# Performance work log

Measured on AMD Instinct MI355X. Metric: run time of the kernel, lower is better.

The kernel has to match this reference:

```python
"""Hybrid diffusion / flow-matching trunk over latent tokens with an un-noised context prefix.

Interleaved layers: layer i uses token mixer (i mod 2):
  0 -> multi-scale pooling mixer (PoolFormer style, centred windows 2/4/8/16 on 4 channel groups)
  1 -> windowed grouped-query attention (+-128 tokens) with per-head sink logits, 2-D axial rotary,
       latent queries also read all context keys in the same softmax.
Every layer is followed by a dense SwiGLU channel mixer. Each sub-layer is adaLN-modulated
(shift/scale/gate from SiLU(c) for latent tokens, SiLU(c_ctx) for context tokens) and wrapped in
sandwich RMSNorm (pre-norm and post-norm; the post-norm output, gated, is added to the residual).

Inputs:  x (BATCH, SEQ, D_MODEL), c (BATCH, D_MODEL), ctx (BATCH, CTX_LEN, D_MODEL), c_ctx (D_MODEL,),
         plus per-layer weights.
Output:  latent stream (BATCH, SEQ, D_MODEL).
"""
import jax, jax.numpy as jnp
from jax import lax

D_MODEL = 2048
BATCH = 16
SEQ = 2048
DEPTH = 4

GRID_W = 64
CTX_LEN = 256
N_MIXERS = 2
N_POOL_LAYERS = (DEPTH + N_MIXERS - 1) // N_MIXERS
N_ATTN_LAYERS = DEPTH // N_MIXERS
POOL_WINDOWS = (2, 4, 8, 16)
N_POOL_GROUPS = len(POOL_WINDOWS)
POOL_GROUP_DIM = D_MODEL // N_POOL_GROUPS
HEAD_DIM = 64
N_HEADS = D_MODEL // HEAD_DIM
N_KV_HEADS = N_HEADS // 8
GQA_GROUP = N_HEADS // N_KV_HEADS
ATTN_DIM = N_HEADS * HEAD_DIM
KV_DIM = N_KV_HEADS * HEAD_DIM
WINDOW = 128
Q_BLOCK = 128
KEY_SPAN = Q_BLOCK + 2 * WINDOW
AXIS_ROPE_DIM = HEAD_DIM // 2
ROPE_BASE = 10000.0
D_FF = -(-8 * D_MODEL // (3 * 256)) * 256
RMS_EPS = 1e-6
NEG_INF = -1e30


def rms_norm(x, g):
    xf = x.astype(jnp.float32)
    y = xf * lax.rsqrt(jnp.mean(xf * xf, axis=-1, keepdims=True) + RMS_EPS)
    return (y * g.astype(jnp.float32)).astype(x.dtype)


def modulate(x, shift, scale):
    return x * (1 + scale) + shift


def axial_rope_tables(L):
    rows_n = L // GRID_W
    row = jnp.repeat(jnp.arange(rows_n), GRID_W).astype(jnp.float32)
    col = jnp.tile(jnp.arange(GRID_W), rows_n).astype(jnp.float32)
    inv = 1.0 / (ROPE_BASE ** (jnp.arange(0, AXIS_ROPE_DIM, 2, dtype=jnp.float32) / AXIS_ROPE_DIM))
    ang_r = row[:, None] * inv[None, :]
    ang_c = col[:, None] * inv[None, :]
    ang = jnp.concatenate([ang_r, ang_r, ang_c, ang_c], axis=-1)
    return jnp.cos(ang), jnp.sin(ang)


def _rotate_half(x):
    x1, x2 = jnp.split(x, 2, axis=-1)
    return jnp.concatenate([-x2, x1], axis=-1)


def apply_axial_rope(x, cos, sin):
    L = x.shape[1]
    bshape = (L,) + (1,) * (x.ndim - 3) + (HEAD_DIM,)
    xf = x.astype(jnp.float32)
    rot = jnp.concatenate([_rotate_half(xf[..., :AXIS_ROPE_DIM]), _rotate_half(xf[..., AXIS_ROPE_DIM:])], axis=-1)
    return (xf * cos.reshape(bshape) + rot * sin.reshape(bshape)).astype(x.dtype)


def multiscale_pool_mixer(h, w_pool, pool_scale):
    B, L, _ = h.shape
    hf = h.astype(jnp.float32)
    cs = jnp.concatenate([jnp.zeros((B, 1, D_MODEL), jnp.float32), jnp.cumsum(hf, axis=1)], axis=1)
    t = jnp.arange(L)
    parts = []
    for g, w in enumerate(POOL_WINDOWS):
        lo = jnp.clip(t - w // 2, 0, L)
        hi = jnp.clip(t + w // 2, 0, L)
        sl = slice(g * POOL_GROUP_DIM, (g + 1) * POOL_GROUP_DIM)
        csg = cs[..., sl]
        mean = (csg[:, hi] - csg[:, lo]) / (hi - lo).astype(jnp.float32)[None, :, None]
        parts.append(mean - hf[..., sl])
    p = jnp.stack(parts, axis=2)
    y = jnp.einsum('blgc,gcd->blgd', p, w_pool.astype(jnp.float32)).reshape(B, L, D_MODEL)
    return (y * pool_scale.astype(jnp.float32)).astype(h.dtype)


def _split_qkv(t, w_qkv):
    B, n, _ = t.shape
    qkv = t @ w_qkv
    q = qkv[..., :ATTN_DIM].reshape(B, n, N_KV_HEADS, GQA_GROUP, HEAD_DIM)
    k = qkv[..., ATTN_DIM:ATTN_DIM + KV_DIM].reshape(B, n, N_KV_HEADS, HEAD_DIM)
    v = qkv[..., ATTN_DIM + KV_DIM:].reshape(B, n, N_KV_HEADS, HEAD_DIM)
    return q, k, v


def windowed_gqa_mixer(h, hc, w_qkv, w_o, sinks, cos, sin, with_ctx_out):
    B, L, _ = h.shape
    Lc = hc.shape[1]
    scale = HEAD_DIM ** -0.5
    q, k, v = _split_qkv(h, w_qkv)
    qc, kc, vc = _split_qkv(hc, w_qkv)
    q = apply_axial_rope(q, cos, sin) * scale
    k = apply_axial_rope(k, cos, sin)
    qc = qc * scale
    pad = ((0, 0), (WINDOW, WINDOW), (0, 0), (0, 0))
    kp = jnp.pad(k, pad)
    vp = jnp.pad(v, pad)
    sink = sinks.astype(jnp.float32).reshape(1, N_KV_HEADS, GQA_GROUP, 1, 1)

    def attend_block(b):
        start = b * Q_BLOCK
        qb = lax.dynamic_slice_in_dim(q, start, Q_BLOCK, axis=1)
        kb = lax.dynamic_slice_in_dim(kp, start, KEY_SPAN, axis=1)
        vb = lax.dynamic_slice_in_dim(vp, start, KEY_SPAN, axis=1)
        s_loc = jnp.einsum('bqhgd,bkhd->bhgqk', qb, kb, preferred_element_type=jnp.float32)
        qpos = start + jnp.arange(Q_BLOCK)
        kpos = start - WINDOW + jnp.arange(KEY_SPAN)
        valid = (jnp.abs(qpos[:, None] - kpos[None, :]) <= WINDOW) & (kpos >= 0)[None, :] & (kpos < L)[None, :]
        s_loc = jnp.where(valid, s_loc, NEG_INF)
        s_ctx = jnp.einsum('bqhgd,bkhd->bhgqk', qb, kc, preferred_element_type=jnp.float32)
        s_snk = jnp.broadcast_to(sink, s_loc.shape[:-1] + (1,))
        p = jax.nn.softmax(jnp.concatenate([s_loc, s_ctx, s_snk], axis=-1), axis=-1)
        o = (jnp.einsum('bhgqk,bkhd->bqhgd', p[..., :KEY_SPAN].astype(v.dtype), vb)
             + jnp.einsum('bhgqk,bkhd->bqhgd', p[..., KEY_SPAN:KEY_SPAN + Lc].astype(v.dtype), vc))
        return o

    o = lax.map(attend_block, jnp.arange(L // Q_BLOCK))
    o = jnp.moveaxis(o, 0, 1).reshape(B, L, ATTN_DIM)
    y = o @ w_o
    if not with_ctx_out:
        return y, None
    s = jnp.einsum('bqhgd,bkhd->bhgqk', qc, kc, preferred_element_type=jnp.float32)
    s_snk = jnp.broadcast_to(sink, s.shape[:-1] + (1,))
    p = jax.nn.softmax(jnp.concatenate([s, s_snk], axis=-1), axis=-1)
    oc = jnp.einsum('bhgqk,bkhd->bqhgd', p[..., :Lc].astype(vc.dtype), vc).reshape(B, Lc, ATTN_DIM)
    return y, oc @ w_o


def swiglu(h, w_gate_up, w_down):
    gu = h @ w_gate_up
    return (jax.nn.silu(gu[..., :D_FF]) * gu[..., D_FF:]) @ w_down


def setup_inputs(seed: int = 0) -> dict:
    key = jax.random.key(seed)
    ks = jax.random.split(key, 17)
    nrm = jax.random.normal
    f32 = jnp.float32
    return {
        'x': nrm(ks[0], (BATCH, SEQ, D_MODEL), f32),
        'c': nrm(ks[1], (BATCH, D_MODEL), f32),
        'ctx': nrm(ks[2], (BATCH, CTX_LEN, D_MODEL), f32),
        'c_ctx': nrm(ks[3], (D_MODEL,), f32),
        'w_ada': nrm(ks[4], (DEPTH, D_MODEL, 6 * D_MODEL), f32) * (0.5 * D_MODEL ** -0.5),
        'b_ada': 0.02 * nrm(ks[5], (DEPTH, 6 * D_MODEL), f32),
        'norm_pre_mix': 1.0 + 0.05 * nrm(ks[6], (DEPTH, D_MODEL), f32),
        'norm_post_mix': 1.0 + 0.05 * nrm(ks[7], (DEPTH, D_MODEL), f32),
        'norm_pre_ffn': 1.0 + 0.05 * nrm(ks[8], (DEPTH, D_MODEL), f32),
        'norm_post_ffn': 1.0 + 0.05 * nrm(ks[9], (DEPTH, D_MODEL), f32),
        'w_pool': nrm(ks[10], (N_POOL_LAYERS, N_POOL_GROUPS, POOL_GROUP_DIM, POOL_GROUP_DIM), f32) * POOL_GROUP_DIM ** -0.5,
        'pool_scale': 1.0 + 0.05 * nrm(ks[11], (N_POOL_LAYERS, D_MODEL), f32),
        'w_qkv': nrm(ks[12], (N_ATTN_LAYERS, D_MODEL, ATTN_DIM + 2 * KV_DIM), f32) * D_MODEL ** -0.5,
        'w_o': nrm(ks[13], (N_ATTN_LAYERS, ATTN_DIM, D_MODEL), f32) * ATTN_DIM ** -0.5,
        'attn_sinks': 0.5 * nrm(ks[14], (N_ATTN_LAYERS, N_HEADS), f32),
        'w_gate_up': nrm(ks[15], (DEPTH, D_MODEL, 2 * D_FF), f32) * D_MODEL ** -0.5,
        'w_down': nrm(ks[16], (DEPTH, D_FF, D_MODEL), f32) * D_FF ** -0.5,
    }


def reference(x, c, ctx, c_ctx, w_ada, b_ada, norm_pre_mix, norm_post_mix, norm_pre_ffn, norm_post_ffn,
              w_pool, pool_scale, w_qkv, w_o, attn_sinks, w_gate_up, w_down):
    L = x.shape[1]
    cos, sin = axial_rope_tables(L)
    silu_c = jax.nn.silu(c)
    silu_cc = jax.nn.silu(c_ctx)
    for i in range(DEPTH):
        last = i == DEPTH - 1
        ada = silu_c @ w_ada[i] + b_ada[i]
        sh1, sc1, g1, sh2, sc2, g2 = jnp.split(ada[:, None, :], 6, axis=-1)
        ada_c = silu_cc @ w_ada[i] + b_ada[i]
        csh1, csc1, cg1, csh2, csc2, cg2 = jnp.split(ada_c, 6, axis=-1)

        h = modulate(rms_norm(x, norm_pre_mix[i]), sh1, sc1)
        hc = modulate(rms_norm(ctx, norm_pre_mix[i]), csh1, csc1)
        j = i // N_MIXERS
        if i % N_MIXERS == 0:
            y = multiscale_pool_mixer(h, w_pool[j], pool_scale[j])
            yc = None if last else multiscale_pool_mixer(hc, w_pool[j], pool_scale[j])
        else:
            y, yc = windowed_gqa_mixer(h, hc, w_qkv[j], w_o[j], attn_sinks[j], cos, sin, not last)
        x = x + g1 * rms_norm(y, norm_post_mix[i])
        if not last:
            ctx = ctx + cg1 * rms_norm(yc, norm_post_mix[i])

        h = modulate(rms_norm(x, norm_pre_ffn[i]), sh2, sc2)
        x = x + g2 * rms_norm(swiglu(h, w_gate_up[i], w_down[i]), norm_post_ffn[i])
        if not last:
            hc = modulate(rms_norm(ctx, norm_pre_ffn[i]), csh2, csc2)
            ctx = ctx + cg2 * rms_norm(swiglu(hc, w_gate_up[i], w_down[i]), norm_post_ffn[i])
    return x
```

## Files before the change

kernel.hip:

```cpp
#include <hip/hip_runtime.h>
#include <cstdio>
#include <cstdint>

#ifndef WGM_GU
#define WGM_GU 8
#endif
#ifndef WGM_PL
#define WGM_PL 2
#endif
#ifndef WGM_QKV
#define WGM_QKV 8
#endif
#ifndef FILL_STOP
#define FILL_STOP 16u
#endif
#ifndef SWI_SP2
#define SWI_SP2 true
#endif
#ifndef SWI_ALIGN
#define SWI_ALIGN true
#endif

#define GAS __attribute__((address_space(1)))
#define LAS __attribute__((address_space(3)))
namespace pg8 {
#define PG8_LAS __attribute__((address_space(3)))
typedef unsigned short bf16_t;
typedef short bf16x8 __attribute__((ext_vector_type(8)));
typedef float f32x4 __attribute__((ext_vector_type(4)));
typedef float f32x2 __attribute__((ext_vector_type(2)));
typedef unsigned u32x4 __attribute__((ext_vector_type(4)));
typedef unsigned u32x2 __attribute__((ext_vector_type(2)));
typedef __bf16 bf16x2_t __attribute__((ext_vector_type(2)));
constexpr int BM = 256, BK = 64, HALF = 128, HTB = HALF * BK * 2  , STAGE_BYTES = 8 * HTB, NXCD = 8;

__host__ __device__ __forceinline__ int lds_byte(int r, int c) { const int st = (r >> 4) * 2 + (c >> 5), rr = r & 15, cc = c & 31, ob = rr * 64 + cc * 2; return st * 1024 + (ob ^ (((ob >> 9) & 1) << 5)); }
__host__ __device__ __forceinline__ void stage_rc(int b, int& R, int& C) { const int st = b / 1024, sb = b % 1024, swz = sb ^ (((sb >> 9) & 1) << 5); R = (st >> 1) * 16 + swz / 64; C = (st & 1) * 32 + (swz % 64) / 2; }
__host__ __device__ __forceinline__ int perm32(int rho) { const int n = rho >> 4, i = rho & 15; return 8 * (i >> 2) + 4 * n + (i & 3); }

struct Unit { int pm, pn; };
struct Gemm { const GAS bf16_t* A; const GAS bf16_t* Bt; int M, N, K, lda, ldb, agrp, agst; };

struct StaticOrder {
    static constexpr bool DYN = false;
    int nM, nN, nwg, G, c, WGM, rev;
    __host__ __device__ void init(int M, int N, int G_, int c_, int wgm = 4) { nM = M / BM; nN = N / BM; nwg = nM * nN; G = G_; c = c_; WGM = wgm; rev = 0; }
    __host__ __device__ bool next(int i, Unit& u) const {
        const long L = (long)i * G + c; if (L >= nwg) return false;
        int wgid = (int)L; { const int q = nwg / NXCD, r = nwg % NXCD, xcd = wgid % NXCD, cnt = xcd < r ? q + 1 : q; int off = wgid / NXCD; if (rev) off = cnt - 1 - off;
            wgid = (xcd < r ? xcd * (q + 1) : r * (q + 1) + (xcd - r) * q) + off; }
        const int nig = WGM * nN, gid = wgid / nig, fm = gid * WGM, gsz = (nM - fm) < WGM ? (nM - fm) : WGM;
        u.pm = fm + ((wgid % nig) % gsz); u.pn = (wgid % nig) / gsz; return true;
    }
};

struct DynOrder {
    static constexpr bool DYN = true;
    int nM, nN, nwg, G, c, WGM; GAS unsigned* heads; PG8_LAS volatile int* slot;
    __device__ void init(int M, int N, int G_, int c_, int wgm, GAS unsigned* h, PG8_LAS volatile int* sl) { nM = M / BM; nN = N / BM; nwg = nM * nN; G = G_; c = c_; WGM = wgm; heads = h; slot = sl; }
    __device__ void chunk(int x, int& base, int& cnt) const { const int q = nwg / NXCD, r = nwg % NXCD; cnt = x < r ? q + 1 : q; base = x < r ? x * (q + 1) : r * (q + 1) + (x - r) * q; }
    __device__ int dealt(int x) const { return (2 * G - x + NXCD - 1) / NXCD; }
    __device__ void map(int wgid, Unit& u) const {
        const int nig = WGM * nN, gid = wgid / nig, fm = gid * WGM, gsz = (nM - fm) < WGM ? (nM - fm) : WGM;
        u.pm = fm + ((wgid % nig) % gsz); u.pn = (wgid % nig) / gsz; }
    __device__ bool next(int i, Unit& u) const {
        const long L = (long)i * G + c; if (L >= nwg) return false;
        int base, cnt; chunk((int)(L % NXCD), base, cnt); map(base + (int)(L / NXCD), u); return true; }
    __device__ unsigned issue(int tid, int hq) const {
        unsigned v = 0u;
        if (tid < NXCD) v = __hip_atomic_fetch_add(heads + ((hq + tid) & (NXCD - 1)) * 64, tid == 0 ? 1u : 0u, __ATOMIC_RELAXED, __HIP_MEMORY_SCOPE_AGENT);
        return v; }
    __device__ bool resolve(int tid, unsigned pend, int& hq, Unit& u) const {
        if (tid < 64) {
            int w = -1, qs = hq;
#pragma unroll 1
            for (int k = 0; k < NXCD; ++k) {
                const int q = (hq + k) & (NXCD - 1); int base, cnt; chunk(q, base, cnt);
                unsigned t = (unsigned)__builtin_amdgcn_readlane((int)pend, k);
                int off = dealt(q) + (int)t;
                if (off >= cnt) continue;
                if (k > 0) { unsigned tt = 0u; if (tid == 0) tt = __hip_atomic_fetch_add(heads + q * 64, 1u, __ATOMIC_RELAXED, __HIP_MEMORY_SCOPE_AGENT);
                    t = (unsigned)__builtin_amdgcn_readfirstlane((int)tt); off = dealt(q) + (int)t; if (off >= cnt) continue; }
                w = base + off; qs = q; break;
            }
            if (tid == 0) { slot[0] = w; slot[1] = qs; }
        }
        asm volatile("s_waitcnt lgkmcnt(0)" ::: "memory"); __builtin_amdgcn_s_barrier();
        const int w = __builtin_amdgcn_readfirstlane(slot[0]); hq = __builtin_amdgcn_readfirstlane(slot[1]);
        if (w < 0) return false;
        map(w, u); return true; }
};

__device__ __forceinline__ unsigned cvtpk(float lo, float hi) { f32x2 v = {lo, hi}; bf16x2_t b = __builtin_convertvector(v, bf16x2_t); return __builtin_bit_cast(unsigned, b); }


struct EpiPlain {
    static constexpr bool PERM = true;
    GAS bf16_t* O; int ldc; const GAS float* cscale;
    __device__ __forceinline__ void operator()(const f32x4 (&acc)[2][2][4][2], const Unit& u, int wr, int wc, int fr, int fq) const {
        const int row0 = u.pm * BM + wr * 64 + fr, col0 = u.pn * BM + wc * 32 + 8 * fq;
        f32x4 sv[2][2];
#pragma unroll
        for (int bj = 0; bj < 2; ++bj)
#pragma unroll
            for (int n = 0; n < 2; ++n) sv[bj][n] = cscale ? *(const GAS f32x4*)(cscale + col0 + bj * HALF + 4 * n) : (f32x4){1.f, 1.f, 1.f, 1.f};
#pragma unroll
        for (int ai = 0; ai < 2; ++ai)
#pragma unroll
            for (int m = 0; m < 4; ++m) { GAS bf16_t* rowp = O + (size_t)(row0 + ai * HALF + m * 16) * ldc + col0;
#pragma unroll
                for (int bj = 0; bj < 2; ++bj) { const f32x4 v0 = acc[ai][bj][m][0] * sv[bj][0], v1 = acc[ai][bj][m][1] * sv[bj][1];
                    u32x4 w; w.x = cvtpk(v0[0], v0[1]); w.y = cvtpk(v0[2], v0[3]); w.z = cvtpk(v1[0], v1[1]); w.w = cvtpk(v1[2], v1[3]);
                    *(GAS u32x4*)(rowp + bj * HALF) = w; } }
    }
};
__device__ __forceinline__ float silu_mul(float g, float u) { return g * u * __builtin_amdgcn_rcpf(1.0f + __builtin_amdgcn_exp2f(-1.4426950408889634f * g)); }
struct EpiSwiGLU {
    static constexpr bool PERM = true;
    GAS bf16_t* O; int ldc;
    __device__ __forceinline__ void operator()(const f32x4 (&acc)[2][2][4][2], const Unit& u, int wr, int wc, int fr, int fq) const {
        const int row0 = u.pm * BM + wr * 64 + fr, col0 = u.pn * HALF + wc * 32 + 8 * fq;
#pragma unroll
        for (int ai = 0; ai < 2; ++ai)
#pragma unroll
            for (int m = 0; m < 4; ++m) { GAS bf16_t* rowp = O + (size_t)(row0 + ai * HALF + m * 16) * ldc + col0;
                const f32x4 g0 = acc[ai][0][m][0], g1 = acc[ai][0][m][1], u0 = acc[ai][1][m][0], u1 = acc[ai][1][m][1];
                u32x4 w; w.x = cvtpk(silu_mul(g0[0], u0[0]), silu_mul(g0[1], u0[1])); w.y = cvtpk(silu_mul(g0[2], u0[2]), silu_mul(g0[3], u0[3]));
                w.z = cvtpk(silu_mul(g1[0], u1[0]), silu_mul(g1[1], u1[1])); w.w = cvtpk(silu_mul(g1[2], u1[2]), silu_mul(g1[3], u1[3]));
                __builtin_nontemporal_store(w, (GAS u32x4*)rowp); }
    }
};
struct EpiQKV {
    static constexpr bool PERM = false;
    GAS bf16_t* Q; GAS bf16_t* Kb; GAS bf16_t* Vb; const GAS float* tab; int nlat, vld;
    __device__ __forceinline__ void operator()(const f32x4 (&acc)[2][2][4][2], const Unit& u, int wr, int wc, int fr, int fq) const {
        const int row0 = u.pm * BM + wr * 64 + fr;
        if (u.pn == 9) {
#pragma unroll
            for (int ai = 0; ai < 2; ++ai)
#pragma unroll
                for (int m = 0; m < 4; ++m) { const int row = row0 + ai * HALF + m * 16;
#pragma unroll
                    for (int bj = 0; bj < 2; ++bj)
#pragma unroll
                        for (int n = 0; n < 2; ++n) { const f32x4 v = acc[ai][bj][m][n]; const unsigned w0 = cvtpk(v[0], v[1]), w1 = cvtpk(v[2], v[3]);
                            GAS bf16_t* p = Vb + ((size_t)((2 * bj + (wc >> 1)) * vld + (row >> 6)) * 64 + (32 * (wc & 1) + 16 * n + 4 * fq)) * 64 + (row & 63);
                            p[0] = (bf16_t)(w0 & 0xffffu); p[64] = (bf16_t)(w0 >> 16); p[128] = (bf16_t)(w1 & 0xffffu); p[192] = (bf16_t)(w1 >> 16); } }
            return;
        }
        const bool isq = u.pn < 8; const float sc = isq ? 0.125f * 1.4426950408889634f : 1.0f;   const bool lat = u.pm * BM < nlat;
        GAS bf16_t* base = isq ? Q + (size_t)u.pn * BM : Kb; const int ldc = isq ? 2048 : 256; const int col0 = wc * 32 + 8 * fq;
#pragma unroll
        for (int ai = 0; ai < 2; ++ai)
#pragma unroll
            for (int m = 0; m < 4; ++m) { const int row = row0 + ai * HALF + m * 16; GAS bf16_t* rowp = base + (size_t)row * ldc + col0;
                f32x4 cs0 = {1.f, 0.f, 1.f, 0.f}, cs1 = {1.f, 0.f, 1.f, 0.f};
                if (lat) { const int t = row & 2047, pos = (wc & 1) ? (t & 63) : (t >> 6); const GAS f32x4* tp = (const GAS f32x4*)(tab + (size_t)(pos * 16 + 4 * fq) * 2); cs0 = tp[0]; cs1 = tp[1]; }
#pragma unroll
                for (int bj = 0; bj < 2; ++bj) { const f32x4 x1 = acc[ai][bj][m][0] * sc, x2 = acc[ai][bj][m][1] * sc;
                    const float a0 = x1[0] * cs0[0] - x2[0] * cs0[1], a1 = x1[1] * cs0[2] - x2[1] * cs0[3], a2 = x1[2] * cs1[0] - x2[2] * cs1[1], a3 = x1[3] * cs1[2] - x2[3] * cs1[3];
                    const float b0 = x2[0] * cs0[0] + x1[0] * cs0[1], b1 = x2[1] * cs0[2] + x1[1] * cs0[3], b2 = x2[2] * cs1[0] + x1[2] * cs1[1], b3 = x2[3] * cs1[2] + x1[3] * cs1[3];
                    u32x4 w; w.x = cvtpk(a0, a1); w.y = cvtpk(a2, a3); w.z = cvtpk(b0, b1); w.w = cvtpk(b2, b3);
                    *(GAS u32x4*)(rowp + bj * HALF) = w; } }
    }
};

template <class Epi, class Sched, bool ALIGN_EPI = true, bool SP2 = true>
__device__ __forceinline__ void gemm_phase(PG8_LAS unsigned char* lds, const int tid, const Gemm g, const Sched& S, const Epi& E) {
    const int wid = __builtin_amdgcn_readfirstlane(tid >> 6), lane = tid & 63, wr = wid >> 2, wc = wid & 3, fr = lane & 15, fq = lane >> 4;
    const int K = g.K, nt = K / BK;
    unsigned voffA[2], voffB[2];
#pragma unroll
    for (int i = 0; i < 2; ++i) { int R, C; stage_rc(tid * 16 + i * 8192, R, C); const int Rb = Epi::PERM ? ((R & ~31) + perm32(R & 31)) : R;
        voffA[i] = (unsigned)(R * g.lda + C) * 2u; voffB[i] = (unsigned)(Rb * g.ldb + C) * 2u; }
    const size_t kstep = (size_t)(BK * 2);
    const size_t hstepA = (size_t)HALF * g.lda * 2, hstepB = (size_t)HALF * g.ldb * 2;
    const size_t tstepA = 2 * hstepA, tstepB = 2 * hstepB;
    const unsigned ldsw = (unsigned)wid * 1024u;
    const int aoff = lds_byte(wr * 64 + fr, fq * 8), boff = lds_byte(wc * 32 + fr, fq * 8);
#define PG8_SA(b, h) (((b) * 2 + (h)) * HTB)
#define PG8_SB(b, h) ((4 + (b) * 2 + (h)) * HTB)
#define PG8_STAGE(bufoff, gbase, voff) do { _Pragma("unroll") for (int _i = 0; _i < 2; ++_i) \
        __builtin_amdgcn_global_load_lds((const GAS unsigned*)((const GAS char*)(gbase) + (voff)[_i]), (PG8_LAS unsigned*)(lds + (bufoff) + ldsw + _i * 8192), 16, 0, 0); } while (0)
#define PG8_LDA(dst, b, h) do { _Pragma("unroll") for (int m = 0; m < 4; ++m) _Pragma("unroll") for (int k = 0; k < 2; ++k) dst[m][k] = *(const PG8_LAS bf16x8*)(lds + PG8_SA(b, h) + aoff + m * 2048 + k * 1024); } while (0)
#define PG8_LDB(dst, b, h) do { _Pragma("unroll") for (int n = 0; n < 2; ++n) _Pragma("unroll") for (int k = 0; k < 2; ++k) dst[n][k] = *(const PG8_LAS bf16x8*)(lds + PG8_SB(b, h) + boff + n * 2048 + k * 1024); } while (0)
#define PG8_MMA(ai, bj, At, Bt) do { __builtin_amdgcn_s_setprio(1); _Pragma("unroll") for (int m = 0; m < 4; ++m) _Pragma("unroll") for (int n = 0; n < 2; ++n) _Pragma("unroll") for (int k = 0; k < 2; ++k) \
        acc[ai][bj][m][n] = __builtin_amdgcn_mfma_f32_16x16x32_bf16(Bt[n][k], At[m][k], acc[ai][bj][m][n], 0, 0, 0); __builtin_amdgcn_s_setprio(0); } while (0)
#define PG8_WAIT_V(n) asm volatile("s_waitcnt vmcnt(" #n ")" ::: "memory")
#define PG8_WAIT_L(n) asm volatile("s_waitcnt lgkmcnt(" #n ")" ::: "memory")
#define PG8_BAR __builtin_amdgcn_s_barrier()
#define PG8_SCHED __builtin_amdgcn_sched_barrier(0)
#define PG8_ABASE(u) ((const GAS char*)g.A + (size_t)(u).pm * tstepA + (g.agrp ? (size_t)((u).pn / g.agrp) * (size_t)g.agst * 2 : (size_t)0))
    Unit cur, nxt; int ui = 0;
    if (!S.next(0, cur)) return;
    __builtin_amdgcn_s_waitcnt(0);
    f32x4 acc[2][2][4][2];
#pragma unroll
    for (int a = 0; a < 2; ++a)
#pragma unroll
        for (int b = 0; b < 2; ++b)
#pragma unroll
            for (int m = 0; m < 4; ++m)
#pragma unroll
                for (int n = 0; n < 2; ++n) acc[a][b][m][n] = (f32x4){0.f, 0.f, 0.f, 0.f};
    bf16x8 At[4][2], B0[2][2], B1[2][2];
    const GAS char* cA = PG8_ABASE(cur); const GAS char* cB = (const GAS char*)g.Bt + (size_t)cur.pn * tstepB;
    if constexpr (SP2) {
        PG8_STAGE(PG8_SB(0, 0), cB, voffB); PG8_STAGE(PG8_SB(0, 1), cB + hstepB, voffB); PG8_STAGE(PG8_SA(0, 0), cA, voffA); PG8_STAGE(PG8_SA(0, 1), cA + hstepA, voffA);
        if (wr == 1) PG8_BAR;
        PG8_WAIT_V(2); PG8_BAR;
        PG8_STAGE(PG8_SB(1, 0), cB + kstep, voffB); PG8_STAGE(PG8_SA(1, 0), cA + kstep, voffA); PG8_STAGE(PG8_SB(1, 1), cB + hstepB + kstep, voffB);
        PG8_WAIT_V(6); PG8_BAR;
    } else {
        PG8_STAGE(PG8_SB(0, 0), cB, voffB); PG8_STAGE(PG8_SA(0, 0), cA, voffA); PG8_STAGE(PG8_SB(0, 1), cB + hstepB, voffB); PG8_STAGE(PG8_SA(0, 1), cA + hstepA, voffA);
        if (wr == 1) PG8_BAR;
        PG8_WAIT_V(4); PG8_BAR;
        PG8_STAGE(PG8_SB(1, 0), cB + kstep, voffB); PG8_STAGE(PG8_SA(1, 0), cA + kstep, voffA); PG8_STAGE(PG8_SB(1, 1), cB + hstepB + kstep, voffB);
        PG8_WAIT_V(6); PG8_BAR;
    }
    bool has_next = false; int hq = 0; unsigned pend = 0u; Unit nn;
    if constexpr (Sched::DYN) { has_next = S.next(1, nxt); hq = (int)(__builtin_amdgcn_s_getreg((3 << 11) | 20) & (NXCD - 1)); }
    for (;;) {
        if constexpr (!Sched::DYN) has_next = S.next(ui + 1, nxt);
        const GAS char* nA = has_next ? PG8_ABASE(nxt) : cA; const GAS char* nB = has_next ? (const GAS char*)g.Bt + (size_t)nxt.pn * tstepB : cB;
        for (int t = 0; t < nt; t += 2) {
            const bool last = (t == nt - 2);
            const GAS char* a1 = cA + (size_t)(t + 1) * kstep;
            const GAS char* a2 = last ? nA : cA + (size_t)(t + 2) * kstep; const GAS char* b2 = last ? nB : cB + (size_t)(t + 2) * kstep;
            const GAS char* a3 = a2 + kstep; const GAS char* b3 = b2 + kstep;
            if constexpr (SP2) {
            PG8_LDB(B0, 0, 0); PG8_LDB(B1, 0, 1); PG8_SCHED; PG8_LDA(At, 0, 0); PG8_STAGE(PG8_SA(1, 1), a1 + hstepA, voffA);
            PG8_WAIT_V(8); PG8_WAIT_L(0); PG8_BAR; PG8_MMA(0, 0, At, B0); PG8_MMA(0, 1, At, B1); PG8_BAR; PG8_SCHED;
            PG8_LDA(At, 0, 1); PG8_STAGE(PG8_SB(0, 0), b2, voffB); PG8_STAGE(PG8_SB(0, 1), b2 + hstepB, voffB); PG8_STAGE(PG8_SA(0, 0), a2, voffA);
            PG8_WAIT_V(8); PG8_WAIT_L(0); PG8_BAR; PG8_MMA(1, 0, At, B0); PG8_MMA(1, 1, At, B1); PG8_BAR; PG8_SCHED;
            PG8_LDB(B0, 1, 0); PG8_LDB(B1, 1, 1); PG8_SCHED; PG8_LDA(At, 1, 0); PG8_STAGE(PG8_SA(0, 1), a2 + hstepA, voffA);
            PG8_WAIT_V(8); PG8_WAIT_L(0); PG8_BAR; PG8_MMA(0, 0, At, B0); PG8_MMA(0, 1, At, B1); PG8_BAR; PG8_SCHED;
            PG8_LDA(At, 1, 1); PG8_STAGE(PG8_SB(1, 0), b3, voffB); PG8_STAGE(PG8_SB(1, 1), b3 + hstepB, voffB); PG8_STAGE(PG8_SA(1, 0), a3, voffA);
            PG8_WAIT_V(8); PG8_WAIT_L(0); PG8_BAR; PG8_MMA(1, 0, At, B0); PG8_MMA(1, 1, At, B1); PG8_BAR; PG8_SCHED;
                    } else {
            PG8_LDB(B0, 0, 0); PG8_SCHED; PG8_LDA(At, 0, 0); PG8_STAGE(PG8_SA(1, 1), a1 + hstepA, voffA);
            PG8_WAIT_L(8); PG8_BAR; PG8_WAIT_L(0); PG8_MMA(0, 0, At, B0); PG8_BAR; PG8_SCHED;
            PG8_LDB(B1, 0, 1); PG8_STAGE(PG8_SB(0, 0), b2, voffB);
            PG8_BAR; PG8_WAIT_L(0); PG8_MMA(0, 1, At, B1); PG8_BAR;
            PG8_LDA(At, 0, 1); PG8_STAGE(PG8_SA(0, 0), a2, voffA);
            PG8_BAR; PG8_WAIT_L(0); PG8_MMA(1, 0, At, B0); PG8_BAR; PG8_SCHED;
            PG8_STAGE(PG8_SB(0, 1), b2 + hstepB, voffB);
            PG8_WAIT_V(6); PG8_BAR; PG8_MMA(1, 1, At, B1); PG8_BAR;
            PG8_LDB(B0, 1, 0); PG8_SCHED; PG8_LDA(At, 1, 0); PG8_STAGE(PG8_SA(0, 1), a2 + hstepA, voffA);
            PG8_WAIT_L(8); PG8_BAR; PG8_WAIT_L(0); PG8_MMA(0, 0, At, B0); PG8_BAR; PG8_SCHED;
            PG8_LDB(B1, 1, 1); PG8_STAGE(PG8_SB(1, 0), b3, voffB);
            PG8_BAR; PG8_WAIT_L(0); PG8_MMA(0, 1, At, B1); PG8_BAR;
            PG8_LDA(At, 1, 1); PG8_STAGE(PG8_SA(1, 0), a3, voffA);
            PG8_BAR; PG8_WAIT_L(0); PG8_MMA(1, 0, At, B0); PG8_BAR; PG8_SCHED;
            PG8_STAGE(PG8_SB(1, 1), b3 + hstepB, voffB);
            PG8_WAIT_V(6); PG8_BAR; PG8_MMA(1, 1, At, B1); PG8_BAR;
            }
        }
        if constexpr (ALIGN_EPI) { if (wr == 0) PG8_BAR; }
        if constexpr (Sched::DYN) { if (has_next) pend = S.issue(tid, hq); }
        E(acc, cur, wr, wc, fr, fq);
        if (!has_next) break;
        bool has_nn = false;
        if constexpr (Sched::DYN) has_nn = S.resolve(tid, pend, hq, nn);
#pragma unroll
        for (int a = 0; a < 2; ++a)
#pragma unroll
            for (int b = 0; b < 2; ++b)
#pragma unroll
                for (int m = 0; m < 4; ++m)
#pragma unroll
                    for (int n = 0; n < 2; ++n) acc[a][b][m][n] = (f32x4){0.f, 0.f, 0.f, 0.f};
        cur = nxt; cA = nA; cB = nB; ++ui;
        if constexpr (Sched::DYN) { nxt = nn; has_next = has_nn; }
        if constexpr (ALIGN_EPI) { if (wr == 1) PG8_BAR; }
    }
    PG8_WAIT_V(0);
    if constexpr (!ALIGN_EPI) { if (wr == 0) PG8_BAR; }
    PG8_BAR;
#undef PG8_ABASE
#undef PG8_SA
#undef PG8_SB
#undef PG8_STAGE
#undef PG8_LDA
#undef PG8_LDB
#undef PG8_MMA
#undef PG8_WAIT_V
#undef PG8_WAIT_L
#undef PG8_BAR
#undef PG8_SCHED
}
}

constexpr int NWAVES = 8;
constexpr int D = 2048, NB = 16, SEQ = 2048, CTXL = 256, DEPTH = 4, DFF = 5632, NGU = 2 * DFF, NQKV = 2560, KVD = 256, HD = 64, NHEAD = 32, NKVH = 4;
constexpr int ML = NB * SEQ, MC = NB * CTXL, MT = ML + MC;
constexpr int NADA = 6 * D;
constexpr float RMS_EPS = 1e-6f;

constexpr size_t MiB = 1u << 20;
constexpr size_t WS_CTL = 0, CTL_ZERO_BYTES = 1 * MiB;
constexpr size_t WS_ADA = 1 * MiB;
constexpr size_t WS_ROPE = 5 * MiB;
constexpr size_t WS_Y2 = 6 * MiB;
constexpr size_t WS_XB = 1026 * MiB;
constexpr size_t WS_H = 38 * MiB;
constexpr size_t WS_Y = 182 * MiB;
constexpr size_t WS_ACT = 326 * MiB;
constexpr size_t WS_Q = 326 * MiB, WS_K = 470 * MiB, WS_V = 488 * MiB, WS_O = 506 * MiB, WS_P = 326 * MiB;
constexpr size_t WS_WGU = 722 * MiB, WS_WD = 898 * MiB, WS_WQKV = 986 * MiB, WS_WO = 1006 * MiB, WS_WP = 1022 * MiB, WS_END = 1170 * MiB;
static_assert(WS_ACT + (size_t)MT * DFF * 2 <= WS_WGU && WS_O + (size_t)MT * D * 2 <= WS_WGU && WS_Y + (size_t)MT * D * 2 <= WS_ACT && WS_H + (size_t)MT * D * 2 <= WS_Y, "d_ws map");
static_assert(WS_WGU + (size_t)DEPTH * NGU * D * 2 <= WS_WD && WS_WD + (size_t)DEPTH * D * DFF * 2 <= WS_WQKV && WS_WQKV + (size_t)2 * NQKV * D * 2 <= WS_WO && WS_WO + (size_t)2 * D * D * 2 <= WS_WP && WS_WP + (size_t)2 * D * 512 * 2 <= WS_XB && WS_XB + (size_t)MT * D * 2 <= WS_END, "d_ws weights");
constexpr int CW_BAR = 4096;
constexpr int CW_ADA0 = 32768 + 2048;
constexpr int CW_FA = 32768 + 1024;
constexpr int CW_FQ = 32768;
constexpr int CW_DQ = 65536;

constexpr int LDS_BYTES = 147456;
constexpr int LDSCTL_OFF = LDS_BYTES - 512;
constexpr int MISC_OFF = LDSCTL_OFF + 64;

typedef unsigned short bf16;
typedef unsigned v4u __attribute__((ext_vector_type(4)));
typedef unsigned v2u __attribute__((ext_vector_type(2)));
typedef float f32x4 __attribute__((ext_vector_type(4)));
typedef float f32x16 __attribute__((ext_vector_type(16)));
typedef short bf16x8 __attribute__((ext_vector_type(8)));
typedef short s16x4 __attribute__((ext_vector_type(4)));
typedef GAS unsigned gu32;
typedef GAS float gf32; typedef const GAS float cgf32; typedef GAS bf16 gb16; typedef const GAS bf16 cgb16;
#define RLX_AGENT __ATOMIC_RELAXED, __HIP_MEMORY_SCOPE_AGENT
#define LDS_WAIT() asm volatile("s_waitcnt lgkmcnt(0)" ::: "memory")
using pg8::cvtpk;

#define XB_TMO      128
#define XB_XCNT(j)  (256  + 64 * (j))
#define XB_XSUB(j)  (1280 + 64 * (j))
#define XB_XGEN(j)  (2304 + 64 * (j))
#define XB_TOP      3328
#define XB_TOPGEN   3392
#define XCD_BAR_WORDS 3456
#define XB_SPIN_CAP (1u << 18)

__device__ __forceinline__ unsigned xb_ld(unsigned* p)              { return __hip_atomic_load(p, __ATOMIC_RELAXED, __HIP_MEMORY_SCOPE_AGENT); }
__device__ __forceinline__ unsigned xb_add(unsigned* p, unsigned v) { return __hip_atomic_fetch_add(p, v, __ATOMIC_RELAXED, __HIP_MEMORY_SCOPE_AGENT); }
__device__ __forceinline__ unsigned xb_xcc_id() { return (unsigned)__builtin_amdgcn_s_getreg((3 << 11) | 20) & 0xFu; }
#define XB_SPIN(cond, bar) do { unsigned _sp = 0; while (cond) { __builtin_amdgcn_s_sleep(1); \
    if ((++_sp & 255u) == 0u) { if (xb_ld(&(bar)[XB_TMO])) break; if (_sp > XB_SPIN_CAP) { atomicAdd(&(bar)[XB_TMO], 1u); break; } } } } while (0)

struct XcdBarrier { unsigned* bar; unsigned x; volatile LAS unsigned* st; };

__device__ __forceinline__ XcdBarrier xcd_barrier_post(unsigned* bar, volatile LAS unsigned* st) {
    XcdBarrier b; b.bar = bar; b.x = xb_xcc_id(); b.st = st;
    if (threadIdx.x == 0) (void)xb_add(&bar[XB_XCNT(b.x)], 1u);
    return b;
}
__device__ __forceinline__ void xcd_barrier_complete(unsigned* bar, unsigned x, unsigned& nloc, unsigned& nx) {
    const unsigned G = gridDim.x * gridDim.y * gridDim.z;
    unsigned sum, cnt, mine, sp = 0u;
    for (;;) {
        sum = 0u; cnt = 0u; mine = 0u;
#pragma unroll
        for (unsigned j = 0; j < 16; ++j) { const unsigned c = xb_ld(&bar[XB_XCNT(j)]); sum += c; cnt += (c > 0u) ? 1u : 0u; mine = (j == x) ? c : mine; }
        if (sum == G) break;
        __builtin_amdgcn_s_sleep(1);
        if ((++sp & 255u) == 0u) { if (xb_ld(&bar[XB_TMO])) break; if (sp > XB_SPIN_CAP) { atomicAdd(&bar[XB_TMO], 1u); break; } }
    }
    nloc = mine > 0u ? mine : 1u; nx = cnt > 0u ? cnt : 1u;
}
__device__ __forceinline__ void xcd_barrier(const XcdBarrier& b) {
    asm volatile("s_waitcnt vmcnt(0)" ::: "memory");
    __syncthreads();
    if (threadIdx.x == 0) {
        unsigned* bar = b.bar;
        __builtin_amdgcn_s_waitcnt(0);
        unsigned nloc = b.st[0], nx = b.st[1];
        if (nloc == 0u) { xcd_barrier_complete(bar, b.x, nloc, nx); b.st[0] = nloc; b.st[1] = nx; }
        const unsigned old = xb_add(&bar[XB_XSUB(b.x)], 1u);
        const unsigned gen = old / nloc;
        if (old + 1u == (gen + 1u) * nloc) {
            __builtin_amdgcn_fence(__ATOMIC_RELEASE, "agent");
            asm volatile("s_waitcnt vmcnt(0)" ::: "memory");
            const unsigned og = xb_add(&bar[XB_TOP], 1u);
            const unsigned tg = og / nx;
            if (og + 1u == (tg + 1u) * nx) xb_add(&bar[XB_TOPGEN], 1u);
            else XB_SPIN(xb_ld(&bar[XB_TOPGEN]) == tg, bar);
            __builtin_amdgcn_fence(__ATOMIC_ACQUIRE, "agent");
            xb_add(&bar[XB_XGEN(b.x)], 1u);
            asm volatile("s_waitcnt vmcnt(0)" ::: "memory");
        } else {
            XB_SPIN(xb_ld(&bar[XB_XGEN(b.x)]) == gen, bar);
            __builtin_amdgcn_fence(__ATOMIC_ACQUIRE, "agent");
            asm volatile("s_waitcnt vmcnt(0)" ::: "memory");
        }
    }
    __syncthreads();
}

struct Args { const float* in[17]; float* out; unsigned char* ws; int ph_lo, ph_hi; };
#define GIN(k) ((cgf32*)args.in[k])
struct Frame {
    LAS unsigned char* lds;
    volatile LAS unsigned* MISC;
    gu32* ctl;
    int tid, lane, wave, vcu, G, bx;
    GAS unsigned char* ws;
};

__device__ __forceinline__ float wave_sum(float v) {
#define WS_DPP(ctrl) v += __int_as_float(__builtin_amdgcn_update_dpp(0, __float_as_int(v), (ctrl), 0xF, 0xF, true))
    WS_DPP(0xB1); WS_DPP(0x4E); WS_DPP(0x141); WS_DPP(0x140);
#undef WS_DPP
    const float a = __int_as_float(__builtin_amdgcn_readlane(__float_as_int(v), 0)), b = __int_as_float(__builtin_amdgcn_readlane(__float_as_int(v), 16));
    const float c = __int_as_float(__builtin_amdgcn_readlane(__float_as_int(v), 32)), d = __int_as_float(__builtin_amdgcn_readlane(__float_as_int(v), 48));
    return (a + b) + (c + d);
}

__device__ __forceinline__ void p0_transpose_item(cgf32* W, int ldw, gb16* WT, int ldk, int k0, int n0, int drow0, LAS float* scr, int lane) {
    f32x4 v[16];
#pragma unroll
    for (int i = 0; i < 16; ++i) v[i] = __builtin_nontemporal_load((const GAS f32x4*)(W + (size_t)(k0 + 4 * i + (lane >> 4)) * ldw + n0 + 4 * (lane & 15)));
#pragma unroll
    for (int i = 0; i < 16; ++i) { LAS float* d = scr + (4 * i + (lane >> 4)) * 65 + 4 * (lane & 15); d[0] = v[i].x; d[1] = v[i].y; d[2] = v[i].z; d[3] = v[i].w; }
    LDS_WAIT(); asm volatile("" ::: "memory");
    const int c = lane & 7;
#pragma unroll
    for (int j = 0; j < 8; ++j) { const int n = (lane >> 3) + 8 * j; const LAS float* s = scr + (8 * c) * 65 + n;
        v4u o; o.x = cvtpk(s[0 * 65], s[1 * 65]); o.y = cvtpk(s[2 * 65], s[3 * 65]); o.z = cvtpk(s[4 * 65], s[5 * 65]); o.w = cvtpk(s[6 * 65], s[7 * 65]);
        __builtin_nontemporal_store(o, (GAS v4u*)(WT + (size_t)(drow0 + n) * ldk + k0 + 8 * c)); }
    LDS_WAIT(); asm volatile("" ::: "memory");
}

constexpr int I_GU = (D / 64) * (NGU / 64), I_D = (DFF / 64) * (D / 64), I_QKV = (D / 64) * (NQKV / 64), I_O = (D / 64) * (D / 64), I_P = (512 / 64) * (512 / 64);
__device__ __forceinline__ int conv_count(int l) { return I_GU + I_D + ((l & 1) ? I_QKV + I_O : 4 * I_P); }
__device__ __forceinline__ void conv_layer_item(const Args& args, GAS unsigned char* ws, int l, int r, LAS float* scr, int lane) {
    if (r < I_GU) { const int q = r, nblk = NGU / 64, k0 = 64 * (q / nblk), n0 = 64 * (q % nblk);
        const int nn = n0 < DFF ? n0 : n0 - DFF, drow = (nn >> 7) * 256 + (n0 < DFF ? 0 : 128) + (nn & 127);
        p0_transpose_item(GIN(15) + (size_t)l * D * NGU, NGU, (gb16*)(ws + WS_WGU) + (size_t)l * NGU * D, D, k0, n0, drow, scr, lane); return; } r -= I_GU;
    if (r < I_D) { const int q = r, nblk = D / 64, k0 = 64 * (q / nblk), n0 = 64 * (q % nblk);
        p0_transpose_item(GIN(16) + (size_t)l * DFF * D, D, (gb16*)(ws + WS_WD) + (size_t)l * D * DFF, DFF, k0, n0, n0, scr, lane); return; } r -= I_D;
    const int j = l >> 1;
    if (l & 1) {
        if (r < I_QKV) { const int q = r, nblk = NQKV / 64, k0 = 64 * (q / nblk), n0 = 64 * (q % nblk);
            p0_transpose_item(GIN(12) + (size_t)j * D * NQKV, NQKV, (gb16*)(ws + WS_WQKV) + (size_t)j * NQKV * D, D, k0, n0, n0, scr, lane); return; } r -= I_QKV;
        { const int q = r, nblk = D / 64, k0 = 64 * (q / nblk), n0 = 64 * (q % nblk);
            p0_transpose_item(GIN(13) + (size_t)j * D * D, D, (gb16*)(ws + WS_WO) + (size_t)j * D * D, D, k0, n0, n0, scr, lane); }
    } else { const int jg = 4 * j + r / I_P, q = r % I_P, nblk = 512 / 64, k0 = 64 * (q / nblk), n0 = 64 * (q % nblk);
        p0_transpose_item(GIN(10) + (size_t)jg * 512 * 512, 512, (gb16*)(ws + WS_WP) + (size_t)jg * 512 * 512, 512, k0, n0, n0, scr, lane); }
}
__device__ __forceinline__ bool conv_batch(const Args& args, GAS unsigned char* ws, LAS unsigned char* lds, int l, int batch, int tid) {
    const int wave = __builtin_amdgcn_readfirstlane(tid >> 6), r = batch * NWAVES + wave;
    if (r < conv_count(l)) conv_layer_item(args, ws, l, r, (LAS float*)(lds + wave * 16896), tid & 63);
    return true;
}
__device__ __forceinline__ void conv_drain(const Args& args, GAS unsigned char* ws, LAS unsigned char* lds, int l, int tid) {
    volatile LAS int* st = (volatile LAS int*)(lds + MISC_OFF) + 40;
    const int nb = (conv_count(l) + NWAVES - 1) / NWAVES;
    GAS unsigned* q = (GAS unsigned*)(ws + WS_CTL) + CW_FQ + 64 * l;
    unsigned nxt = 0u;
    if (tid == 0) nxt = __hip_atomic_fetch_add(q, 1u, RLX_AGENT);
    for (;;) {
        __syncthreads();
        if (tid == 0) st[0] = (int)nxt;
        __syncthreads();
        const int b = __builtin_amdgcn_readfirstlane(st[0]);
        if (b >= nb) break;
        if (tid == 0) nxt = __hip_atomic_fetch_add(q, 1u, RLX_AGENT);
        conv_batch(args, ws, lds, l, b, tid);
    }
    __syncthreads();
}
__device__ __forceinline__ void xcd_barrier_fill(const XcdBarrier& b, const Args& args, GAS unsigned char* ws, LAS unsigned char* lds, int fl, int nf, int tid) {
    volatile LAS int* st = (volatile LAS int*)(lds + MISC_OFF) + 40;
    asm volatile("s_waitcnt vmcnt(0)" ::: "memory");
    __syncthreads();
    if (tid == 0) {
        unsigned* bar = b.bar;
        __builtin_amdgcn_s_waitcnt(0);
        unsigned nloc = b.st[0], nx = b.st[1];
        if (nloc == 0u) { xcd_barrier_complete(bar, b.x, nloc, nx); b.st[0] = nloc; b.st[1] = nx; }
        (void)__hip_atomic_fetch_add((GAS unsigned*)(ws + WS_CTL) + CW_FA, 1u, RLX_AGENT);
        const unsigned old = xb_add(&bar[XB_XSUB(b.x)], 1u);
        const unsigned gen = old / nloc;
        if (old + 1u == (gen + 1u) * nloc) {
            __builtin_amdgcn_fence(__ATOMIC_RELEASE, "agent");
            asm volatile("s_waitcnt vmcnt(0)" ::: "memory");
            const unsigned og = xb_add(&bar[XB_TOP], 1u);
            const unsigned tg = og / nx;
            if (og + 1u == (tg + 1u) * nx) xb_add(&bar[XB_TOPGEN], 1u);
            else XB_SPIN(xb_ld(&bar[XB_TOPGEN]) == tg, bar);
            __builtin_amdgcn_fence(__ATOMIC_ACQUIRE, "agent");
            xb_add(&bar[XB_XGEN(b.x)], 1u);
            asm volatile("s_waitcnt vmcnt(0)" ::: "memory");
            st[1] = 1;
        } else { st[1] = 0; st[2] = (int)gen; }
    }
    __syncthreads();
    if (st[1] == 0) {
        const int nb = (conv_count(fl) + NWAVES - 1) / NWAVES;
        bool dry = false; unsigned sp = 0u;
        for (;;) {
            if (tid == 0) {
                unsigned* bar = b.bar;
                int code = -1;
                const bool rel = xb_ld(&bar[XB_XGEN(b.x)]) != (unsigned)st[2] || ((++sp & 1023u) == 0u && xb_ld(&bar[XB_TMO]) != 0u);
                if (!rel && !dry) {
                    const unsigned G = gridDim.x, arr = __hip_atomic_load((GAS unsigned*)(ws + WS_CTL) + CW_FA, RLX_AGENT);
                    if (arr - (unsigned)nf * G < G - FILL_STOP) code = (int)__hip_atomic_fetch_add((GAS unsigned*)(ws + WS_CTL) + CW_FQ + 64 * fl, 1u, RLX_AGENT);
                }
                st[0] = code; st[1] = rel ? 1 : 0;
            }
            __syncthreads();
            const int code = __builtin_amdgcn_readfirstlane(st[0]); const int rel = __builtin_amdgcn_readfirstlane(st[1]);
            if (rel) break;
            if (code >= 0 && code < nb) conv_batch(args, ws, lds, fl, code, tid);
            else { if (code >= nb) dry = true; __builtin_amdgcn_s_sleep(2); }
            __syncthreads();
        }
        if (tid == 0) { __builtin_amdgcn_fence(__ATOMIC_ACQUIRE, "agent"); asm volatile("s_waitcnt vmcnt(0)" ::: "memory"); }
    }
    __syncthreads();
}

__device__ __forceinline__ void p0_prologue(Frame& F, const Args& args) {
    GAS unsigned char* ws = F.ws;
    if (F.bx == 0) { for (int e = F.tid; e < 64 * 16; e += NWAVES * 64) { const int pos = e >> 4, i = e & 15;
        const float inv = 1.0f / __builtin_powf(10000.0f, (float)(2 * i) / 32.0f); const float ang = (float)pos * inv;
        gf32* t = (gf32*)(ws + WS_ROPE) + 2 * e; t[0] = __builtin_cosf(ang); t[1] = __builtin_sinf(ang); } }
    {
        LAS float* S = (LAS float*)F.lds;
        cgf32* cin = GIN(1); cgf32* cctx = GIN(3); cgf32* w_ada = GIN(4); cgf32* b_ada = GIN(5); gf32* ada = (gf32*)(ws + WS_ADA);
        for (int cb = F.bx; cb < (DEPTH * NADA) / 256; cb += F.G) {
            __syncthreads();
            for (int k = F.tid; k < D; k += NWAVES * 64) {
                float v[17];
#pragma unroll
                for (int b = 0; b < 16; ++b) v[b] = cin[b * D + k];
                v[16] = cctx[k];
                __builtin_amdgcn_sched_barrier(0);
#pragma unroll
                for (int b = 0; b < 17; ++b) S[k * 17 + b] = v[b] / (1.0f + __expf(-v[b]));
            }
            __syncthreads();
            const int l = cb / (NADA / 256), cblk = cb % (NADA / 256), col = cblk * 256 + 4 * F.lane;
            cgf32* W = w_ada + (size_t)l * D * NADA + col;
            f32x4 acc[17];
#pragma unroll
            for (int b = 0; b < 17; ++b) acc[b] = (f32x4){0.f, 0.f, 0.f, 0.f};
            const int k0 = F.wave * 256;
            f32x4 w[8];
#pragma unroll
            for (int u = 0; u < 8; ++u) w[u] = __builtin_nontemporal_load((const GAS f32x4*)(W + (size_t)(k0 + u) * NADA));
            for (int kk = 0; kk < 256; kk += 8) {
                f32x4 wn[8]; const int kn = kk + 8 < 256 ? kk + 8 : kk;
#pragma unroll
                for (int u = 0; u < 8; ++u) wn[u] = __builtin_nontemporal_load((const GAS f32x4*)(W + (size_t)(k0 + kn + u) * NADA));
                __builtin_amdgcn_sched_barrier(0);
#pragma unroll
                for (int u = 0; u < 8; ++u) { const LAS float* sp = S + (k0 + kk + u) * 17;
#pragma unroll
                    for (int b = 0; b < 17; ++b) acc[b] += sp[b] * w[u]; }
                __builtin_amdgcn_sched_barrier(0);
#pragma unroll
                for (int u = 0; u < 8; ++u) w[u] = wn[u];
            }
            __syncthreads();
#pragma unroll
            for (int b = 0; b < 17; ++b) *(LAS f32x4*)(S + ((F.wave * 17 + b) * 256 + 4 * F.lane)) = acc[b];
            __syncthreads();
            for (int o = F.tid; o < 17 * 256; o += NWAVES * 64) { const int b = o >> 8, c = o & 255; float s = b_ada[l * NADA + cblk * 256 + c];
#pragma unroll
                for (int w = 0; w < 8; ++w) s += S[(w * 17 + b) * 256 + c];
                ada[(size_t)(l * 17 + b) * NADA + cblk * 256 + c] = s; }
        }
        asm volatile("s_waitcnt vmcnt(0)" ::: "memory");
        __syncthreads();
        if (F.tid == 0) { int nmine = 0; for (int cb = F.bx; cb < 2 * D / 256; cb += F.G) ++nmine;
            if (nmine) { __builtin_amdgcn_fence(__ATOMIC_RELEASE, "agent"); (void)__hip_atomic_fetch_add((GAS unsigned*)(ws + WS_CTL) + CW_ADA0, (unsigned)nmine, RLX_AGENT); } }
    }
    conv_drain(args, ws, F.lds, 0, F.tid);
}

struct ThinVec { cgf32* adaG; cgf32* wpost; cgf32* adaSc; cgf32* adaSh; cgf32* wpre; };
struct ThinIO { cgf32* xsL; cgf32* xsC; cgb16* xsB; gf32* xdL; gf32* xdC; gb16* xdB; cgb16* Y; cgb16* Y2; gb16* H; bool src_bf, dst_bf, write_h; };
__device__ __forceinline__ f32x4 bf4_to_f(const v2u v) { return (f32x4){__uint_as_float(v.x << 16), __uint_as_float(v.x & 0xffff0000u), __uint_as_float(v.y << 16), __uint_as_float(v.y & 0xffff0000u)}; }
template <bool HAS_Y>
__device__ __forceinline__ void thin_load_row(int r, const ThinIO& io, int lc, f32x4 (&x)[8], v2u (&xr)[8], v2u (&yr)[8], v2u (&y2r)[8]) {
    if (io.src_bf) {
#pragma unroll
        for (int j = 0; j < 8; ++j) xr[j] = __builtin_nontemporal_load((const GAS v2u*)(io.xsB + (size_t)r * D + 256 * j + lc));
    } else {
        cgf32* xs = r < ML ? io.xsL + (size_t)r * D : io.xsC + (size_t)(r - ML) * D;
#pragma unroll
        for (int j = 0; j < 8; ++j) x[j] = __builtin_nontemporal_load((const GAS f32x4*)(xs + 256 * j + lc));
    }
    if (HAS_Y) {
#pragma unroll
        for (int j = 0; j < 8; ++j) yr[j] = __builtin_nontemporal_load((const GAS v2u*)(io.Y + (size_t)r * D + 256 * j + lc));
        if (r >= ML) {
#pragma unroll
            for (int j = 0; j < 8; ++j) y2r[j] = __builtin_nontemporal_load((const GAS v2u*)(io.Y2 + (size_t)(r - ML) * D + 256 * j + lc)); }
    }
}
template <bool HAS_Y>
__device__ __forceinline__ void thin_proc_row(int r, const ThinIO& io, const LAS float* vec, int lc, f32x4 (&x)[8], const v2u (&xr)[8], const v2u (&yr)[8], const v2u (&y2r)[8]) {
    if (io.src_bf) {
#pragma unroll
        for (int j = 0; j < 8; ++j) x[j] = bf4_to_f(xr[j]);
    }
    if (HAS_Y) {
        f32x4 y[8]; float ss = 0.f;
#pragma unroll
        for (int j = 0; j < 8; ++j) { y[j] = bf4_to_f(yr[j]); if (r >= ML) y[j] += bf4_to_f(y2r[j]);
            ss += (y[j].x * y[j].x + y[j].y * y[j].y) + (y[j].z * y[j].z + y[j].w * y[j].w); }
        f32x4 gp[8];
#pragma unroll
        for (int j = 0; j < 8; ++j) gp[j] = *(const LAS f32x4*)(vec + 256 * j + lc);
        const float ry = 1.0f / sqrtf(wave_sum(ss) * (1.0f / D) + RMS_EPS);
#pragma unroll
        for (int j = 0; j < 8; ++j) x[j] += gp[j] * (y[j] * ry);
        if (io.dst_bf) {
#pragma unroll
            for (int j = 0; j < 8; ++j) { v2u o; o.x = cvtpk(x[j].x, x[j].y); o.y = cvtpk(x[j].z, x[j].w); __builtin_nontemporal_store(o, (GAS v2u*)(io.xdB + (size_t)r * D + 256 * j + lc)); x[j] = bf4_to_f(o); }
        } else {
            gf32* xd = r < ML ? io.xdL + (size_t)r * D : io.xdC + (size_t)(r - ML) * D;
#pragma unroll
            for (int j = 0; j < 8; ++j) __builtin_nontemporal_store(x[j], (GAS f32x4*)(xd + 256 * j + lc));
        }
    }
    if (io.write_h) {
        float ss = 0.f;
#pragma unroll
        for (int j = 0; j < 8; ++j) ss += (x[j].x * x[j].x + x[j].y * x[j].y) + (x[j].z * x[j].z + x[j].w * x[j].w);
        f32x4 wm[8];
#pragma unroll
        for (int j = 0; j < 8; ++j) wm[j] = *(const LAS f32x4*)(vec + D + 256 * j + lc);
        const float rx = 1.0f / sqrtf(wave_sum(ss) * (1.0f / D) + RMS_EPS);
        f32x4 sh[8];
#pragma unroll
        for (int j = 0; j < 8; ++j) sh[j] = *(const LAS f32x4*)(vec + 2 * D + 256 * j + lc);
#pragma unroll
        for (int j = 0; j < 8; ++j) { const f32x4 h = (x[j] * rx) * wm[j] + sh[j]; v2u o; o.x = cvtpk(h.x, h.y); o.y = cvtpk(h.z, h.w); *(GAS v2u*)(io.H + (size_t)r * D + 256 * j + lc) = o; }
    }
}
template <bool HAS_Y>
__device__ __forceinline__ void thin_phase(Frame& F, int M, const ThinIO io, const ThinVec tv) {
    const int NGW = F.G * NWAVES, gw = F.vcu * NWAVES + F.wave;
    const int rpl = (ML + NGW - 1) / NGW, l0 = gw * rpl < ML ? gw * rpl : ML, nl = (l0 + rpl < ML ? l0 + rpl : ML) - l0;
    const int Mc = M - ML, rpc = (Mc + NGW - 1) / NGW, c0r = gw * rpc < Mc ? gw * rpc : Mc, nc = (c0r + rpc < Mc ? c0r + rpc : Mc) - c0r, c0 = ML + c0r, nrow = nl + nc;
    const int wl0 = F.vcu * NWAVES * rpl < ML ? F.vcu * NWAVES * rpl : ML - 1, wl1 = (F.vcu * NWAVES + NWAVES) * rpl - 1 < ML ? (F.vcu * NWAVES + NWAVES) * rpl - 1 : ML - 1;
    const int bA = wl0 >> 11, bB = wl1 >> 11;
    LAS float* V = (LAS float*)F.lds;
    for (int e = F.tid; e < 3 * D; e += NWAVES * 64) { const int sl = e >> 11, c = e & (D - 1), b = sl == 0 ? bA : (sl == 1 ? bB : 16);
        if (HAS_Y) V[sl * 3 * D + c] = tv.adaG[(size_t)b * NADA + c] * tv.wpost[c];
        if (io.write_h) { V[sl * 3 * D + D + c] = tv.wpre[c] * (1.0f + tv.adaSc[(size_t)b * NADA + c]); V[sl * 3 * D + 2 * D + c] = tv.adaSh[(size_t)b * NADA + c]; } }
    __syncthreads();
    const int lc = 4 * F.lane;
    f32x4 xa[8], xb[8]; v2u xra[8], xrb[8], ya[8], yb[8], y2a[8], y2b[8];
#define THIN_ROW(i) ((i) < nl ? l0 + (i) : c0 + ((i) - nl))
#define THIN_VEC(r) (V + ((r) >= ML ? 6 * D : (((r) >> 11) != bA ? 3 * D : 0)))
    if (nrow > 0) thin_load_row<HAS_Y>(THIN_ROW(0), io, lc, xa, xra, ya, y2a);
    for (int i = 0; i < nrow; i += 2) {
        if (i + 1 < nrow) thin_load_row<HAS_Y>(THIN_ROW(i + 1), io, lc, xb, xrb, yb, y2b);
        { const int r = THIN_ROW(i); thin_proc_row<HAS_Y>(r, io, THIN_VEC(r), lc, xa, xra, ya, y2a); }
        if (i + 1 < nrow) {
            if (i + 2 < nrow) thin_load_row<HAS_Y>(THIN_ROW(i + 2), io, lc, xa, xra, ya, y2a);
            const int r = THIN_ROW(i + 1); thin_proc_row<HAS_Y>(r, io, THIN_VEC(r), lc, xb, xrb, yb, y2b);
        }
    }
#undef THIN_ROW
#undef THIN_VEC
    __syncthreads();
}

__device__ __forceinline__ void bf8_to_f(const v4u v, float (&f)[8]) {
    f[0] = __uint_as_float(v.x << 16); f[1] = __uint_as_float(v.x & 0xffff0000u); f[2] = __uint_as_float(v.y << 16); f[3] = __uint_as_float(v.y & 0xffff0000u);
    f[4] = __uint_as_float(v.z << 16); f[5] = __uint_as_float(v.z & 0xffff0000u); f[6] = __uint_as_float(v.w << 16); f[7] = __uint_as_float(v.w & 0xffff0000u);
}
__device__ __forceinline__ void pool_phase(Frame& F, int M, cgb16* H, gb16* P) {
    const int NGW = F.G * NWAVES, gw = F.vcu * NWAVES + F.wave, ntask = (M / 32) * 4;
    for (int task = gw; task < ntask; task += NGW) {
        const int g = task & 3, r0 = (task >> 2) * 32;
        const int s0 = r0 < ML ? (r0 & ~(SEQ - 1)) : ML + ((r0 - ML) & ~(CTXL - 1)), Ls = r0 < ML ? SEQ : CTXL, t0 = r0 - s0, half = 1 << g;
        cgb16* Hs = H + (size_t)s0 * D + g * 512 + 8 * F.lane; gb16* Ps = P + (size_t)s0 * D + g * 512 + 8 * F.lane;
        float S[8];
#pragma unroll
        for (int e = 0; e < 8; ++e) S[e] = 0.f;
        {
            v4u w[16];
#pragma unroll
            for (int i = 0; i < 16; ++i) { int tt = t0 - half + i; tt = tt < 0 ? 0 : (tt > Ls - 1 ? Ls - 1 : tt); w[i] = *(const GAS v4u*)(Hs + (size_t)tt * D); }
#pragma unroll
            for (int i = 0; i < 16; ++i) { const int tt = t0 - half + i; const float m = (i < 2 * half && tt >= 0 && tt < Ls) ? 1.f : 0.f; float f[8]; bf8_to_f(w[i], f);
#pragma unroll
                for (int e = 0; e < 8; ++e) S[e] += m * f[e]; }
        }
        for (int tb = t0; tb < t0 + 32; tb += 8) {
            v4u vc[8], va[8], vs[8];
#pragma unroll
            for (int i = 0; i < 8; ++i) { const int t = tb + i; const int ta = t + half > Ls - 1 ? Ls - 1 : t + half, ts = t - half < 0 ? 0 : t - half;
                vc[i] = *(const GAS v4u*)(Hs + (size_t)t * D); va[i] = *(const GAS v4u*)(Hs + (size_t)ta * D); vs[i] = *(const GAS v4u*)(Hs + (size_t)ts * D); }
#pragma unroll
            for (int i = 0; i < 8; ++i) { const int t = tb + i;
                const int lo = t - half > 0 ? t - half : 0, hi = t + half < Ls ? t + half : Ls; const float rc = 1.0f / (float)(hi - lo);
                float c[8]; bf8_to_f(vc[i], c);
                v4u o; o.x = cvtpk(S[0] * rc - c[0], S[1] * rc - c[1]); o.y = cvtpk(S[2] * rc - c[2], S[3] * rc - c[3]); o.z = cvtpk(S[4] * rc - c[4], S[5] * rc - c[5]); o.w = cvtpk(S[6] * rc - c[6], S[7] * rc - c[7]);
                *(GAS v4u*)(Ps + (size_t)t * D) = o;
                const float ma = (t + half < Ls) ? 1.f : 0.f, ms = (t - half >= 0) ? 1.f : 0.f; float fa[8], fs[8]; bf8_to_f(va[i], fa); bf8_to_f(vs[i], fs);
#pragma unroll
                for (int e = 0; e < 8; ++e) S[e] += ma * fa[e] - ms * fs[e]; }
        }
    }
}

namespace att {
constexpr int KPITCH = 144, KBUF = 64 * KPITCH, VPITCH = 144, VBUF = 64 * VPITCH, QPITCH = 144, QBUF = 64 * QPITCH;
constexpr int OFF_K = 0, OFF_V = 2 * KBUF, OFF_Q = 2 * KBUF + 2 * VBUF, ATT_LDS = OFF_Q + 8 * QBUF;
static_assert(ATT_LDS <= LDSCTL_OFF, "attention LDS");
__device__ __forceinline__ int crow(int i, int h) { return (i & 3) + 8 * (i >> 2) + 4 * h; }
#define ATT_BAR() asm volatile("s_waitcnt lgkmcnt(0)\n\ts_barrier" ::: "memory")
#define MFMA32(a, b, c) __builtin_amdgcn_mfma_f32_32x32x16_bf16((a), (b), (c), 0, 0, 0)
__device__ __forceinline__ void att_s(f32x16 (&s)[2][2], const LAS unsigned char* kb_, const LAS unsigned char* qs, int r, int h) {
#pragma unroll
    for (int ds = 0; ds < 4; ++ds) {
        bf16x8 kf[2], qf[2];
#pragma unroll
        for (int x = 0; x < 2; ++x) { kf[x] = *(const LAS bf16x8*)(kb_ + (32 * x + r) * KPITCH + 32 * ds + 16 * h); qf[x] = *(const LAS bf16x8*)(qs + (32 * x + r) * QPITCH + 32 * ds + 16 * h); }
#pragma unroll
        for (int kb = 0; kb < 2; ++kb)
#pragma unroll
            for (int qb = 0; qb < 2; ++qb) { if (ds == 0) { f32x16 z;
#pragma unroll
                    for (int i = 0; i < 16; ++i) z[i] = 0.f;
                    s[kb][qb] = MFMA32(kf[kb], qf[qb], z); } else s[kb][qb] = MFMA32(kf[kb], qf[qb], s[kb][qb]); }
    }
}
__device__ __forceinline__ void att_pv(f32x16 (&o)[2][2], const bf16x8 (&pf)[2][2][2], const LAS unsigned char* vb_, int r, int h) {
#pragma unroll
    for (int kb = 0; kb < 2; ++kb)
#pragma unroll
        for (int st = 0; st < 2; ++st)
#pragma unroll
            for (int db = 0; db < 2; ++db) { const LAS unsigned char* vp = vb_ + (32 * db + r) * VPITCH + (32 * kb + 16 * st + 4 * h) * 2; const s16x4 lo = *(const LAS s16x4*)vp, hi = *(const LAS s16x4*)(vp + 16);
                const bf16x8 vf = (bf16x8){lo[0], lo[1], lo[2], lo[3], hi[0], hi[1], hi[2], hi[3]};
#pragma unroll
                for (int qb = 0; qb < 2; ++qb) o[db][qb] = MFMA32(vf, pf[kb][st][qb], o[db][qb]); }
}
template <bool HAS_PV>
__device__ __forceinline__ void att_x(f32x16 (&o)[2][2], const bf16x8 (&pf)[2][2][2], f32x16 (&s)[2][2], const LAS unsigned char* vb_, const LAS unsigned char* kb_, const LAS unsigned char* qs, int r, int h) {
    s16x4 vlo[2][2][2], vhi[2][2][2];
    bf16x8 kf[4][2], qf[4][2];
#define ATT_LDV(kb) do { _Pragma("unroll") for (int st = 0; st < 2; ++st) _Pragma("unroll") for (int db = 0; db < 2; ++db) { const LAS unsigned char* vp = vb_ + (32 * db + r) * VPITCH + (32 * (kb) + 16 * st + 4 * h) * 2; \
        vlo[kb][st][db] = *(const LAS s16x4*)vp; vhi[kb][st][db] = *(const LAS s16x4*)(vp + 16); } } while (0)
#define ATT_LDKQ(ds) do { _Pragma("unroll") for (int x = 0; x < 2; ++x) { kf[ds][x] = *(const LAS bf16x8*)(kb_ + (32 * x + r) * KPITCH + 32 * (ds) + 16 * h); qf[ds][x] = *(const LAS bf16x8*)(qs + (32 * x + r) * QPITCH + 32 * (ds) + 16 * h); } } while (0)
#define ATT_PVMMA(kb) do { _Pragma("unroll") for (int st = 0; st < 2; ++st) _Pragma("unroll") for (int db = 0; db < 2; ++db) { \
        const bf16x8 vf = (bf16x8){vlo[kb][st][db][0], vlo[kb][st][db][1], vlo[kb][st][db][2], vlo[kb][st][db][3], vhi[kb][st][db][0], vhi[kb][st][db][1], vhi[kb][st][db][2], vhi[kb][st][db][3]}; \
        _Pragma("unroll") for (int qb = 0; qb < 2; ++qb) o[db][qb] = MFMA32(vf, pf[kb][st][qb], o[db][qb]); } } while (0)
#define ATT_SMMA(ds) do { _Pragma("unroll") for (int kb = 0; kb < 2; ++kb) _Pragma("unroll") for (int qb = 0; qb < 2; ++qb) { if ((ds) == 0) { f32x16 z; _Pragma("unroll") for (int i = 0; i < 16; ++i) z[i] = 0.f; \
        s[kb][qb] = MFMA32(kf[0][kb], qf[0][qb], z); } else s[kb][qb] = MFMA32(kf[ds][kb], qf[ds][qb], s[kb][qb]); } } while (0)
    if (HAS_PV) { ATT_LDV(0); ATT_LDV(1); __builtin_amdgcn_sched_barrier(0);
        ATT_PVMMA(0); ATT_LDKQ(0); ATT_LDKQ(1); __builtin_amdgcn_sched_barrier(0);
        ATT_PVMMA(1); ATT_LDKQ(2); ATT_LDKQ(3); __builtin_amdgcn_sched_barrier(0);
    } else { ATT_LDKQ(0); ATT_LDKQ(1); ATT_LDKQ(2); ATT_LDKQ(3); __builtin_amdgcn_sched_barrier(0); }
    ATT_SMMA(0); ATT_SMMA(1); ATT_SMMA(2); ATT_SMMA(3);
    __builtin_amdgcn_sched_barrier(0);
#undef ATT_LDV
#undef ATT_LDKQ
#undef ATT_PVMMA
#undef ATT_SMMA
}
__device__ __forceinline__ void att_softmax(f32x16 (&s)[2][2], f32x16 (&o)[2][2], bf16x8 (&pf)[2][2][2], float (&mx)[2], float (&l)[2], int j, int r, int h) {
    if (j == 0 || j == 4) {
        int rr = r, hh = h; asm volatile("" : "+v"(rr), "+v"(hh));
        const int dq = (j == 0) ? rr - 4 * hh : 4 * hh - rr;
#pragma unroll
        for (int kb = 0; kb < 2; ++kb)
#pragma unroll
            for (int qb = 0; qb < 2; ++qb)
#pragma unroll
                for (int i = 0; i < 16; ++i) { const int c = (32 * kb + (i & 3) + 8 * (i >> 2)) - 32 * qb; const bool bad = (j == 0) ? (dq > c) : (dq > -c); if (bad) s[kb][qb][i] = -1e30f; }
    }
    float mn[2]; bool grow = false;
#pragma unroll
    for (int qb = 0; qb < 2; ++qb) {
        float ra = fmaxf(fmaxf(s[0][qb][0], s[0][qb][1]), s[0][qb][2]), rb = fmaxf(fmaxf(s[1][qb][0], s[1][qb][1]), s[1][qb][2]);
#pragma unroll
        for (int i = 3; i < 15; i += 2) { ra = fmaxf(fmaxf(ra, s[0][qb][i]), s[0][qb][i + 1]); rb = fmaxf(fmaxf(rb, s[1][qb][i]), s[1][qb][i + 1]); }
        float rm = fmaxf(fmaxf(ra, rb), fmaxf(s[0][qb][15], s[1][qb][15]));
        rm = fmaxf(rm, __shfl_xor(rm, 32));
        mn[qb] = fmaxf(mx[qb], rm); grow = grow || (mn[qb] > mx[qb]);
    }
    if (__any(grow)) {
#pragma unroll
        for (int qb = 0; qb < 2; ++qb) { const float alpha = __builtin_amdgcn_exp2f(mx[qb] - mn[qb]); mx[qb] = mn[qb]; l[qb] *= alpha;
#pragma unroll
            for (int db = 0; db < 2; ++db)
#pragma unroll
                for (int i = 0; i < 16; ++i) o[db][qb][i] *= alpha; }
    }
#pragma unroll
    for (int qb = 0; qb < 2; ++qb) {
        float rs0 = 0.f, rs1 = 0.f;
#pragma unroll
        for (int i = 0; i < 16; ++i) { const float p0 = __builtin_amdgcn_exp2f(s[0][qb][i] - mx[qb]), p1 = __builtin_amdgcn_exp2f(s[1][qb][i] - mx[qb]); rs0 += p0; rs1 += p1; s[0][qb][i] = p0; s[1][qb][i] = p1; }
        l[qb] += rs0 + rs1;
    }
#pragma unroll
    for (int kb = 0; kb < 2; ++kb)
#pragma unroll
        for (int st = 0; st < 2; ++st)
#pragma unroll
            for (int qb = 0; qb < 2; ++qb) { v4u pw; pw.x = cvtpk(s[kb][qb][8 * st + 0], s[kb][qb][8 * st + 1]); pw.y = cvtpk(s[kb][qb][8 * st + 2], s[kb][qb][8 * st + 3]);
                pw.z = cvtpk(s[kb][qb][8 * st + 4], s[kb][qb][8 * st + 5]); pw.w = cvtpk(s[kb][qb][8 * st + 6], s[kb][qb][8 * st + 7]); pf[kb][st][qb] = __builtin_bit_cast(bf16x8, pw); }
}
__device__ __forceinline__ void attn_unit(LAS unsigned char* lds, cgb16* Q, cgb16* Kb, cgb16* Vt, gb16* O, cgf32* sinks, int qrow0, int kvh, int nloc, int jlo, int klocbase, int kctx0, const int tid) {
    const int lane = tid & 63, r = lane & 31, h = lane >> 5, wid = __builtin_amdgcn_readfirstlane(tid >> 6);
    const int head = kvh * 8 + wid, ntiles = nloc + 4; const bool trail = wid >= 4;
    LAS unsigned char* qs = lds + OFF_Q + wid * QBUF;
    const int skey = tid >> 3, sch = tid & 7;
#define ATT_TROW(i) ((i) < nloc ? klocbase + 64 * (jlo + (i)) : kctx0 + 64 * ((i) - nloc))
#define ATT_LOADK(i) (*(const GAS v4u*)(Kb + (size_t)(ATT_TROW(i) + skey) * KVD + kvh * HD + sch * 8))
#define ATT_LOADV(i) (*(const GAS v4u*)(Vt + ((size_t)(kvh * (MT / 64) + (ATT_TROW(i) >> 6)) * 64 + skey) * 64 + sch * 8))
#define ATT_WRK(slot, v) (*(LAS v4u*)(lds + OFF_K + (slot) * KBUF + skey * KPITCH + sch * 16) = (v))
#define ATT_WRV(slot, v) (*(LAS v4u*)(lds + OFF_V + (slot) * VBUF + skey * VPITCH + sch * 16) = (v))
    v4u kreg, vreg;
    {
        v4u qv[8];
#pragma unroll
        for (int it = 0; it < 8; ++it) qv[it] = __builtin_nontemporal_load((const GAS v4u*)(Q + (size_t)(qrow0 + (lane >> 3) + 8 * it) * D + head * HD + (lane & 7) * 8));
        kreg = ATT_LOADK(0);
#pragma unroll
        for (int it = 0; it < 8; ++it) *(LAS v4u*)(qs + ((lane >> 3) + 8 * it) * QPITCH + (lane & 7) * 16) = qv[it];
        ATT_WRK(0, kreg);
        kreg = ATT_LOADK(1); vreg = ATT_LOADV(0);
    }
    f32x16 o[2][2];
#pragma unroll
    for (int a = 0; a < 2; ++a)
#pragma unroll
        for (int b = 0; b < 2; ++b)
#pragma unroll
            for (int i = 0; i < 16; ++i) o[a][b][i] = 0.f;
    const float snk = sinks[head] * 1.4426950408889634f;
    float mx[2] = {snk, snk}, l[2] = {h == 0 ? 1.f : 0.f, h == 0 ? 1.f : 0.f};
    bf16x8 pf[2][2][2];
    f32x16 s[2][2];
    ATT_BAR();
    if (trail) ATT_BAR();
#define ATT_STAGE(t) do { if ((t) + 1 < ntiles) ATT_WRK(((t) + 1) & 1, kreg); ATT_WRV((t) & 1, vreg); if ((t) + 2 < ntiles) kreg = ATT_LOADK((t) + 2); if ((t) + 1 < ntiles) vreg = ATT_LOADV((t) + 1); } while (0)
    ATT_STAGE(0);
    att_x<false>(o, pf, s, lds + OFF_V, lds + OFF_K, qs, r, h);
    ATT_BAR();
    att_softmax(s, o, pf, mx, l, nloc > 0 ? jlo : -1, r, h);
    ATT_BAR();
    for (int t = 1; t < ntiles; ++t) {
        ATT_STAGE(t);
        att_x<true>(o, pf, s, lds + OFF_V + ((t - 1) & 1) * VBUF, lds + OFF_K + (t & 1) * KBUF, qs, r, h);
        ATT_BAR();
        att_softmax(s, o, pf, mx, l, t < nloc ? jlo + t : -1, r, h);
        ATT_BAR();
    }
    att_pv(o, pf, lds + OFF_V + ((ntiles - 1) & 1) * VBUF, r, h);
#undef ATT_STAGE
    if (!trail) ATT_BAR();
#pragma unroll
    for (int qb = 0; qb < 2; ++qb) {
        const float lt = l[qb] + __shfl_xor(l[qb], 32), inv = 1.0f / lt;
#pragma unroll
        for (int db = 0; db < 2; ++db)
#pragma unroll
            for (int g = 0; g < 4; ++g) { v2u w; w.x = cvtpk(o[db][qb][4 * g] * inv, o[db][qb][4 * g + 1] * inv); w.y = cvtpk(o[db][qb][4 * g + 2] * inv, o[db][qb][4 * g + 3] * inv);
                *(LAS v2u*)(qs + (32 * qb + r) * QPITCH + (32 * db + 8 * g + 4 * h) * 2) = w; }
    }
    asm volatile("s_waitcnt lgkmcnt(0)" ::: "memory");
#pragma unroll
    for (int it = 0; it < 8; ++it) { const int row = (lane >> 3) + 8 * it; const v4u v = *(const LAS v4u*)(qs + row * QPITCH + (lane & 7) * 16);
        *(GAS v4u*)(O + (size_t)(qrow0 + row) * D + head * HD + (lane & 7) * 8) = v; }
    asm volatile("s_waitcnt lgkmcnt(0)" ::: "memory");
#undef ATT_TROW
#undef ATT_LOADK
#undef ATT_LOADV
#undef ATT_WRK
#undef ATT_WRV
}
}

__device__ __forceinline__ void attn_phase(Frame& F, cgb16* Q, cgb16* Kb, cgb16* Vb, gb16* O, cgf32* sinks, bool with_ctx) {
    for (int u = F.vcu; u < NB * NKVH * (SEQ / 64); u += F.G) {
        const int qt = u & 31, kvh = (u >> 5) & 3, b = u >> 7, t0 = qt * 64;
        const int jlo = 2 - qt > 0 ? 2 - qt : 0, jhi = 33 - qt < 4 ? 33 - qt : 4;
        att::attn_unit(F.lds, Q, Kb, Vb, O, sinks, b * SEQ + t0, kvh, jhi - jlo + 1, jlo, b * SEQ + t0 - 128, ML + b * CTXL, F.tid);
    }
    if (with_ctx) for (int u = F.vcu; u < NB * NKVH * (CTXL / 64); u += F.G) {
        const int qt = u & 3, kvh = (u >> 2) & 3, b = u >> 4;
        att::attn_unit(F.lds, Q, Kb, Vb, O, sinks, ML + b * CTXL + qt * 64, kvh, 0, 0, 0, ML + b * CTXL, F.tid);
    }
}

#define WSP(T, off) ((T)(F.ws + (off)))
#define FRAME_INIT(F) do { F.lds = (LAS unsigned char*)lds; F.MISC = (volatile LAS unsigned*)(F.lds + MISC_OFF); F.tid = threadIdx.x; asm volatile("" : "+v"(F.tid)); F.lane = F.tid & 63; F.wave = __builtin_amdgcn_readfirstlane(F.tid >> 6); \
    F.G = gridDim.x; F.bx = blockIdx.x; asm volatile("" : "+s"(F.bx)); F.vcu = (F.G % 8 == 0) ? (F.bx % 8) * (F.G / 8) + F.bx / 8 : F.bx; { unsigned char* w_ = args.ws; asm volatile("" : "+s"(w_)); F.ws = (GAS unsigned char*)w_; } F.ctl = (gu32*)(F.ws + WS_CTL); } while (0)
__global__ void __launch_bounds__(NWAVES * 64, 2) trunk_fwd(Args args) {
    extern __shared__ __attribute__((aligned(16))) unsigned char lds[];
    for (int u = threadIdx.x; u < (LDS_BYTES - LDSCTL_OFF) / 4; u += NWAVES * 64) ((LAS unsigned*)((LAS unsigned char*)lds + LDSCTL_OFF))[u] = 0u;
    __syncthreads();
    (void)xcd_barrier_post((unsigned*)(args.ws + WS_CTL) + CW_BAR, (volatile LAS unsigned*)((LAS unsigned char*)lds + MISC_OFF) + 8);

#define SEAM_(fillok) do { XcdBarrier bar_; unsigned char* w_ = args.ws; asm volatile("" : "+s"(w_)); bar_.bar = (unsigned*)((GAS unsigned*)(w_ + WS_CTL) + CW_BAR); bar_.x = xb_xcc_id(); bar_.st = (volatile LAS unsigned*)((LAS unsigned char*)lds + MISC_OFF) + 8; \
    if ((fillok) && fill_l >= 1 && fill_l < DEPTH) { int t_ = threadIdx.x; asm volatile("" : "+v"(t_)); xcd_barrier_fill(bar_, args, (GAS unsigned char*)w_, (LAS unsigned char*)lds, fill_l, nfill, t_); ++nfill; } else xcd_barrier(bar_); } while (0)
#define SEAM() SEAM_(false)
#define SEAM_F() SEAM_(true)

    int nfill = 0;
    int fill_l = 1;
    { Frame F; FRAME_INIT(F); p0_prologue(F, args); }
    { Frame F; FRAME_INIT(F); cgf32* ada = WSP(cgf32*, WS_ADA);
        if (F.tid == 0) { unsigned* bar_ = (unsigned*)((GAS unsigned*)(F.ws + WS_CTL) + CW_BAR); unsigned* f_ = (unsigned*)((GAS unsigned*)(F.ws + WS_CTL) + CW_ADA0);
            XB_SPIN(xb_ld(f_) < (unsigned)(2 * D / 256), bar_); __builtin_amdgcn_fence(__ATOMIC_ACQUIRE, "agent"); }
        __syncthreads();
        thin_phase<false>(F, MT, ThinIO{GIN(0), GIN(2), nullptr, nullptr, nullptr, nullptr, nullptr, nullptr, WSP(gb16*, WS_H), false, false, true}, ThinVec{nullptr, nullptr, ada + 1 * D, ada + 0 * D, GIN(6)}); }
    SEAM();

    for (int s = 0; s < 2 * DEPTH; ++s) {
        fill_l = (s >> 1) + 1;
        if (!(s & 1)) {
            if (!(s & 2)) {
                { Frame F; FRAME_INIT(F); pool_phase(F, MT, WSP(cgb16*, WS_H), WSP(gb16*, WS_P)); }
                SEAM();
            } else {
                { Frame F; FRAME_INIT(F); const int l = s >> 1;
                    pg8::Gemm g{WSP(cgb16*, WS_H), WSP(cgb16*, WS_WQKV) + (size_t)(l >> 1) * NQKV * D, MT, NQKV, D, D, D, 0, 0}; pg8::StaticOrder S; S.init(MT, NQKV, F.G, F.bx, WGM_QKV);
                    pg8::EpiQKV E{WSP(gb16*, WS_Q), WSP(gb16*, WS_K), WSP(gb16*, WS_V), WSP(cgf32*, WS_ROPE), ML, MT / 64};
                    pg8::gemm_phase<pg8::EpiQKV, pg8::StaticOrder>(F.lds, F.tid, g, S, E); }
                SEAM_F();
                { Frame F; FRAME_INIT(F); const int l = s >> 1;
                    attn_phase(F, WSP(cgb16*, WS_Q), WSP(cgb16*, WS_K), WSP(cgb16*, WS_V), WSP(gb16*, WS_O), GIN(14) + (l >> 1) * NHEAD, l != DEPTH - 1); }
                SEAM_F();
            }
        } else {
            { Frame F; FRAME_INIT(F); const int l = s >> 1; const int Mx = (l == DEPTH - 1) ? ML : MT;
                pg8::Gemm g{WSP(cgb16*, WS_H), WSP(cgb16*, WS_WGU) + (size_t)l * NGU * D, Mx, NGU, D, D, D, 0, 0}; pg8::DynOrder S; S.init(Mx, NGU, F.G, F.bx, WGM_GU, WSP(GAS unsigned*, WS_CTL) + CW_DQ + l * 512, (volatile LAS int*)(F.lds + MISC_OFF) + 32);
                pg8::EpiSwiGLU E{WSP(gb16*, WS_ACT), DFF};
                pg8::gemm_phase<pg8::EpiSwiGLU, pg8::DynOrder, SWI_ALIGN, SWI_SP2>(F.lds, F.tid, g, S, E); }
            SEAM_F();
        }
        { Frame F; FRAME_INIT(F); const int l = s >> 1; const int Mx = (l == DEPTH - 1) ? ML : MT;
            pg8::Gemm gp; cgf32* cscale = nullptr;
            if (s & 1) gp = pg8::Gemm{WSP(cgb16*, WS_ACT), WSP(cgb16*, WS_WD) + (size_t)l * D * DFF, Mx, D, DFF, DFF, DFF, 0, 0};
            else if (s & 2) gp = pg8::Gemm{WSP(cgb16*, WS_O), WSP(cgb16*, WS_WO) + (size_t)(l >> 1) * D * D, Mx, D, D, D, D, 0, 0};
            else { gp = pg8::Gemm{WSP(cgb16*, WS_P), WSP(cgb16*, WS_WP) + (size_t)(l >> 1) * D * 512, MT, D, 512, D, 512, 2, 512}; cscale = GIN(11) + (l >> 1) * D; }
            const int nparts = (gp.M > ML) ? 3 : 1, Gh = (F.G & 1) ? F.G : F.G / 2;
            for (int part = 0; part < nparts; ++part) {
                pg8::Gemm gq = gp; pg8::StaticOrder S; gb16* Op = WSP(gb16*, WS_Y);
                if (part == 0) { gq.M = ML; S.init(ML, gp.N, F.G, F.bx, WGM_PL); }
                else { const int hf = part - 1, Kh = gp.K / 2; gq.A = gp.A + (size_t)ML * gp.lda + hf * Kh; gq.Bt = gp.Bt + hf * Kh; gq.K = Kh; gq.M = MC;
                    S.init(MC, gp.N, Gh, F.bx % Gh); if (!(F.G & 1) && F.bx / Gh != hf) S.nwg = 0;
                    Op = hf ? WSP(gb16*, WS_Y2) : WSP(gb16*, WS_Y) + (size_t)ML * D; }
                pg8::EpiPlain E{Op, D, cscale};
                pg8::gemm_phase<pg8::EpiPlain, pg8::StaticOrder>(F.lds, F.tid, gq, S, E);
            } }
        SEAM_F();
        { Frame F; FRAME_INIT(F); const int l = s >> 1; if ((s & 1) && l + 1 < DEPTH) conv_drain(args, F.ws, F.lds, l + 1, F.tid); const bool lastl = (l == DEPTH - 1); const int Mx = lastl ? ML : MT;
            cgf32* adal = WSP(cgf32*, WS_ADA) + (size_t)l * 17 * NADA; const int ln = lastl ? l : l + 1; cgf32* adan = WSP(cgf32*, WS_ADA) + (size_t)ln * 17 * NADA;
            const bool odd = s & 1;
            const bool fin = (s == 2 * DEPTH - 1);
            thin_phase<true>(F, Mx, ThinIO{GIN(0), GIN(2), WSP(cgb16*, WS_XB), (gf32*)args.out, nullptr, WSP(gb16*, WS_XB), WSP(cgb16*, WS_Y), WSP(cgb16*, WS_Y2), WSP(gb16*, WS_H), s != 0, !fin, !fin},
                             ThinVec{adal + (odd ? 5 : 2) * D, (odd ? GIN(9) : GIN(7)) + l * D, odd ? adan + 1 * D : adal + 4 * D, odd ? adan + 0 * D : adal + 3 * D, odd ? GIN(6) + ln * D : GIN(8) + l * D}); }
        if (s < 2 * DEPTH - 1) SEAM();
    }
#undef IN
#undef SEAM
#undef SEAM_F
#undef SEAM_
}

constexpr int N_PHASES = 2 + 2 * (3 + 3) + 2 * (4 + 3);

extern "C" void kernel_launch(void* const* d_in, const int* in_sizes, int n_in, void* d_out, int out_size, void* d_ws, size_t ws_size, hipStream_t stream) {
    static int grid = 0;
    if (grid == 0) {
        if (n_in != 17 || in_sizes[0] != ML * D || out_size != ML * D || ws_size < WS_END) { fprintf(stderr, "kernel_launch: unexpected shapes (n_in %d, in0 %d, out %d, ws %zu); nothing launched\n", n_in, n_in > 0 ? in_sizes[0] : -1, out_size, ws_size); grid = -1; return; }
        int dev = 0, cus = 0, per_cu = 0;
        if (hipGetDevice(&dev) != hipSuccess || hipDeviceGetAttribute(&cus, hipDeviceAttributeMultiprocessorCount, dev) != hipSuccess) { fprintf(stderr, "kernel_launch: device query failed\n"); grid = -1; return; }
        if (hipFuncSetAttribute((const void*)trunk_fwd, hipFuncAttributeMaxDynamicSharedMemorySize, LDS_BYTES) != hipSuccess) { fprintf(stderr, "kernel_launch: hipFuncSetAttribute failed\n"); grid = -1; return; }
        if (hipOccupancyMaxActiveBlocksPerMultiprocessor(&per_cu, (const void*)trunk_fwd, NWAVES * 64, LDS_BYTES) != hipSuccess || per_cu < 1)
            fprintf(stderr, "kernel_launch: note: occupancy query reports %d workgroups per CU\n", per_cu);
        (void)hipGetLastError();
        grid = cus;
    }
    if (grid < 0) return;
    if (hipMemsetAsync((char*)d_ws + WS_CTL, 0, CTL_ZERO_BYTES, stream) != hipSuccess) { fprintf(stderr, "kernel_launch: memset failed\n"); return; }
    Args a{};
    for (int i = 0; i < 17; ++i) a.in[i] = (const float*)d_in[i];
    a.out = (float*)d_out; a.ws = (unsigned char*)d_ws;
    a.ph_lo = 0; a.ph_hi = N_PHASES;
    hipLaunchKernelGGL(trunk_fwd, dim3(grid), dim3(NWAVES * 64), LDS_BYTES, stream, a);
    const hipError_t le = hipPeekAtLastError();
    if (le != hipSuccess) fprintf(stderr, "kernel_launch: launch failed: %s\n", hipGetErrorName(le));
}
```

Before: 10.97 ms.

## Batch several phase-level optimizations across QKV epilogue, pooling, attention, and prologue

Stages the V-transpose epilogue through LDS so each lane issues 16-byte coalesced stores instead of scattered 2-byte writes. Folds the pool channel scale into the weight transpose, removing the epilogue scaling. Rewrites the pooling mixer with a sliding register window so each row is loaded once, and splits tail tasks for load balance. In attention it defers rescaling until the running max grows by a threshold, and it prefetches K/V earlier. It also replaces the ADA spin-flag with a grid seam and batches the thin-phase vector loads. The deferred-max softmax carries some overflow risk, and the LDS scratch offset must not overlap the GEMM staging buffers.

```diff
diff --git a/kernel.hip b/kernel.hip
--- a/kernel.hip
+++ b/kernel.hip
@@ -133,19 +133,28 @@
 struct EpiQKV {
     static constexpr bool PERM = false;
     GAS bf16_t* Q; GAS bf16_t* Kb; GAS bf16_t* Vb; const GAS float* tab; int nlat, vld;
+    PG8_LAS unsigned char* scr;
     __device__ __forceinline__ void operator()(const f32x4 (&acc)[2][2][4][2], const Unit& u, int wr, int wc, int fr, int fq) const {
         const int row0 = u.pm * BM + wr * 64 + fr;
         if (u.pn == 9) {
-#pragma unroll
-            for (int ai = 0; ai < 2; ++ai)
-#pragma unroll
-                for (int m = 0; m < 4; ++m) { const int row = row0 + ai * HALF + m * 16;
-#pragma unroll
-                    for (int bj = 0; bj < 2; ++bj)
-#pragma unroll
-                        for (int n = 0; n < 2; ++n) { const f32x4 v = acc[ai][bj][m][n]; const unsigned w0 = cvtpk(v[0], v[1]), w1 = cvtpk(v[2], v[3]);
-                            GAS bf16_t* p = Vb + ((size_t)((2 * bj + (wc >> 1)) * vld + (row >> 6)) * 64 + (32 * (wc & 1) + 16 * n + 4 * fq)) * 64 + (row & 63);
-                            p[0] = (bf16_t)(w0 & 0xffffu); p[64] = (bf16_t)(w0 >> 16); p[128] = (bf16_t)(w1 & 0xffffu); p[192] = (bf16_t)(w1 >> 16); } }
+            const int lane = fr + 16 * fq; PG8_LAS unsigned char* sb = scr + (wr * 4 + wc) * 1984;
+#pragma unroll
+            for (int ai = 0; ai < 2; ++ai) { const int tile = u.pm * (BM / 64) + wr + 2 * ai;
+#pragma unroll
+                for (int bj = 0; bj < 2; ++bj)
+#pragma unroll
+                    for (int n = 0; n < 2; ++n)
+#pragma unroll
+                        for (int mh = 0; mh < 2; ++mh) {
+#pragma unroll
+                            for (int mm = 0; mm < 2; ++mm) { const f32x4 v = acc[ai][bj][2 * mh + mm][n]; const unsigned w0 = cvtpk(v[0], v[1]), w1 = cvtpk(v[2], v[3]);
+                                PG8_LAS bf16_t* q = (PG8_LAS bf16_t*)(sb + (4 * fq) * 80 + (16 * mm + fr) * 2);
+                                q[0] = (bf16_t)(w0 & 0xffffu); q[40] = (bf16_t)(w0 >> 16); q[80] = (bf16_t)(w1 & 0xffffu); q[120] = (bf16_t)(w1 >> 16); }
+                            asm volatile("" ::: "memory");
+                            const u32x4 o = *(const PG8_LAS u32x4*)(sb + (lane >> 2) * 80 + (lane & 3) * 16);
+                            *(GAS u32x4*)(Vb + ((size_t)((2 * bj + (wc >> 1)) * vld + tile) * 64 + (32 * (wc & 1) + 16 * n + (lane >> 2))) * 64 + 32 * mh + 8 * (lane & 3)) = o;
+                            asm volatile("" ::: "memory");
+                        } }
             return;
         }
         const bool isq = u.pn < 8; const float sc = isq ? 0.125f * 1.4426950408889634f : 1.0f;   const bool lat = u.pm * BM < nlat;
@@ -311,7 +320,6 @@
 static_assert(WS_ACT + (size_t)MT * DFF * 2 <= WS_WGU && WS_O + (size_t)MT * D * 2 <= WS_WGU && WS_Y + (size_t)MT * D * 2 <= WS_ACT && WS_H + (size_t)MT * D * 2 <= WS_Y, "d_ws map");
 static_assert(WS_WGU + (size_t)DEPTH * NGU * D * 2 <= WS_WD && WS_WD + (size_t)DEPTH * D * DFF * 2 <= WS_WQKV && WS_WQKV + (size_t)2 * NQKV * D * 2 <= WS_WO && WS_WO + (size_t)2 * D * D * 2 <= WS_WP && WS_WP + (size_t)2 * D * 512 * 2 <= WS_XB && WS_XB + (size_t)MT * D * 2 <= WS_END, "d_ws weights");
 constexpr int CW_BAR = 4096;
-constexpr int CW_ADA0 = 32768 + 2048;
 constexpr int CW_FA = 32768 + 1024;
 constexpr int CW_FQ = 32768;
 constexpr int CW_DQ = 65536;
@@ -431,6 +439,23 @@
     LDS_WAIT(); asm volatile("" ::: "memory");
 }
 
+__device__ __forceinline__ void p0_transpose_item_scaled(cgf32* W, int ldw, gb16* WT, int ldk, int k0, int n0, int drow0, LAS float* scr, int lane, cgf32* rs) {
+    f32x4 v[16]; float f[8];
+#pragma unroll
+    for (int i = 0; i < 16; ++i) v[i] = __builtin_nontemporal_load((const GAS f32x4*)(W + (size_t)(k0 + 4 * i + (lane >> 4)) * ldw + n0 + 4 * (lane & 15)));
+#pragma unroll
+    for (int j = 0; j < 8; ++j) f[j] = rs[n0 + (lane >> 3) + 8 * j];
+#pragma unroll
+    for (int i = 0; i < 16; ++i) { LAS float* d = scr + (4 * i + (lane >> 4)) * 65 + 4 * (lane & 15); d[0] = v[i].x; d[1] = v[i].y; d[2] = v[i].z; d[3] = v[i].w; }
+    LDS_WAIT(); asm volatile("" ::: "memory");
+    const int c = lane & 7;
+#pragma unroll
+    for (int j = 0; j < 8; ++j) { const int n = (lane >> 3) + 8 * j; const LAS float* s = scr + (8 * c) * 65 + n; const float g = f[j];
+        v4u o; o.x = cvtpk(s[0 * 65] * g, s[1 * 65] * g); o.y = cvtpk(s[2 * 65] * g, s[3 * 65] * g); o.z = cvtpk(s[4 * 65] * g, s[5 * 65] * g); o.w = cvtpk(s[6 * 65] * g, s[7 * 65] * g);
+        __builtin_nontemporal_store(o, (GAS v4u*)(WT + (size_t)(drow0 + n) * ldk + k0 + 8 * c)); }
+    LDS_WAIT(); asm volatile("" ::: "memory");
+}
+
 constexpr int I_GU = (D / 64) * (NGU / 64), I_D = (DFF / 64) * (D / 64), I_QKV = (D / 64) * (NQKV / 64), I_O = (D / 64) * (D / 64), I_P = (512 / 64) * (512 / 64);
 __device__ __forceinline__ int conv_count(int l) { return I_GU + I_D + ((l & 1) ? I_QKV + I_O : 4 * I_P); }
 __device__ __forceinline__ void conv_layer_item(const Args& args, GAS unsigned char* ws, int l, int r, LAS float* scr, int lane) {
@@ -446,7 +471,7 @@
         { const int q = r, nblk = D / 64, k0 = 64 * (q / nblk), n0 = 64 * (q % nblk);
             p0_transpose_item(GIN(13) + (size_t)j * D * D, D, (gb16*)(ws + WS_WO) + (size_t)j * D * D, D, k0, n0, n0, scr, lane); }
     } else { const int jg = 4 * j + r / I_P, q = r % I_P, nblk = 512 / 64, k0 = 64 * (q / nblk), n0 = 64 * (q % nblk);
-        p0_transpose_item(GIN(10) + (size_t)jg * 512 * 512, 512, (gb16*)(ws + WS_WP) + (size_t)jg * 512 * 512, 512, k0, n0, n0, scr, lane); }
+        p0_transpose_item_scaled(GIN(10) + (size_t)jg * 512 * 512, 512, (gb16*)(ws + WS_WP) + (size_t)jg * 512 * 512, 512, k0, n0, n0, scr, lane, GIN(11) + (size_t)jg * 512); }
 }
 __device__ __forceinline__ bool conv_batch(const Args& args, GAS unsigned char* ws, LAS unsigned char* lds, int l, int batch, int tid) {
     const int wave = __builtin_amdgcn_readfirstlane(tid >> 6), r = batch * NWAVES + wave;
@@ -568,15 +593,13 @@
 #pragma unroll
             for (int b = 0; b < 17; ++b) *(LAS f32x4*)(S + ((F.wave * 17 + b) * 256 + 4 * F.lane)) = acc[b];
             __syncthreads();
-            for (int o = F.tid; o < 17 * 256; o += NWAVES * 64) { const int b = o >> 8, c = o & 255; float s = b_ada[l * NADA + cblk * 256 + c];
+            const float bias = b_ada[l * NADA + cblk * 256 + (F.tid & 255)];
+            for (int o = F.tid; o < 17 * 256; o += NWAVES * 64) { const int b = o >> 8, c = o & 255; float s = bias;
 #pragma unroll
                 for (int w = 0; w < 8; ++w) s += S[(w * 17 + b) * 256 + c];
                 ada[(size_t)(l * 17 + b) * NADA + cblk * 256 + c] = s; }
         }
-        asm volatile("s_waitcnt vmcnt(0)" ::: "memory");
         __syncthreads();
-        if (F.tid == 0) { int nmine = 0; for (int cb = F.bx; cb < 2 * D / 256; cb += F.G) ++nmine;
-            if (nmine) { __builtin_amdgcn_fence(__ATOMIC_RELEASE, "agent"); (void)__hip_atomic_fetch_add((GAS unsigned*)(ws + WS_CTL) + CW_ADA0, (unsigned)nmine, RLX_AGENT); } }
     }
     conv_drain(args, ws, F.lds, 0, F.tid);
 }
@@ -651,15 +674,26 @@
     const int wl0 = F.vcu * NWAVES * rpl < ML ? F.vcu * NWAVES * rpl : ML - 1, wl1 = (F.vcu * NWAVES + NWAVES) * rpl - 1 < ML ? (F.vcu * NWAVES + NWAVES) * rpl - 1 : ML - 1;
     const int bA = wl0 >> 11, bB = wl1 >> 11;
     LAS float* V = (LAS float*)F.lds;
-    for (int e = F.tid; e < 3 * D; e += NWAVES * 64) { const int sl = e >> 11, c = e & (D - 1), b = sl == 0 ? bA : (sl == 1 ? bB : 16);
-        if (HAS_Y) V[sl * 3 * D + c] = tv.adaG[(size_t)b * NADA + c] * tv.wpost[c];
-        if (io.write_h) { V[sl * 3 * D + D + c] = tv.wpre[c] * (1.0f + tv.adaSc[(size_t)b * NADA + c]); V[sl * 3 * D + 2 * D + c] = tv.adaSh[(size_t)b * NADA + c]; } }
-    __syncthreads();
     const int lc = 4 * F.lane;
     f32x4 xa[8], xb[8]; v2u xra[8], xrb[8], ya[8], yb[8], y2a[8], y2b[8];
 #define THIN_ROW(i) ((i) < nl ? l0 + (i) : c0 + ((i) - nl))
 #define THIN_VEC(r) (V + ((r) >= ML ? 6 * D : (((r) >> 11) != bA ? 3 * D : 0)))
     if (nrow > 0) thin_load_row<HAS_Y>(THIN_ROW(0), io, lc, xa, xra, ya, y2a);
+    static_assert(3 * D == 12 * NWAVES * 64, "vector staging: 12 elements per thread");
+#pragma unroll
+    for (int k0 = 0; k0 < 12; k0 += 6) {
+        float vg[6], vp[6], vr[6], vs[6], vh[6];
+#pragma unroll
+        for (int k = 0; k < 6; ++k) { const int e = F.tid + (k0 + k) * NWAVES * 64, sl = e >> 11, c = e & (D - 1), b = sl == 0 ? bA : (sl == 1 ? bB : 16);
+            if (HAS_Y) { vg[k] = tv.adaG[(size_t)b * NADA + c]; vp[k] = tv.wpost[c]; }
+            vr[k] = tv.wpre[c]; vs[k] = tv.adaSc[(size_t)b * NADA + c]; vh[k] = tv.adaSh[(size_t)b * NADA + c]; }
+        __builtin_amdgcn_sched_barrier(0);
+#pragma unroll
+        for (int k = 0; k < 6; ++k) { const int e = F.tid + (k0 + k) * NWAVES * 64, sl = e >> 11, c = e & (D - 1);
+            if (HAS_Y) V[sl * 3 * D + c] = vg[k] * vp[k];
+            V[sl * 3 * D + D + c] = vr[k] * (1.0f + vs[k]); V[sl * 3 * D + 2 * D + c] = vh[k]; }
+    }
+    __syncthreads();
     for (int i = 0; i < nrow; i += 2) {
         if (i + 1 < nrow) thin_load_row<HAS_Y>(THIN_ROW(i + 1), io, lc, xb, xrb, yb, y2b);
         { const int r = THIN_ROW(i); thin_proc_row<HAS_Y>(r, io, THIN_VEC(r), lc, xa, xra, ya, y2a); }
@@ -677,40 +711,52 @@
     f[0] = __uint_as_float(v.x << 16); f[1] = __uint_as_float(v.x & 0xffff0000u); f[2] = __uint_as_float(v.y << 16); f[3] = __uint_as_float(v.y & 0xffff0000u);
     f[4] = __uint_as_float(v.z << 16); f[5] = __uint_as_float(v.z & 0xffff0000u); f[6] = __uint_as_float(v.w << 16); f[7] = __uint_as_float(v.w & 0xffff0000u);
 }
+template <int HALF>
+__device__ __forceinline__ void pool_task(cgb16* Hs, gb16* Ps, const int t0, const int Ls, const int nrows) {
+    constexpr int W = 8 + 2 * HALF;
+    v4u win[W];
+#define POOL_LD(t) (*(const GAS v4u*)(Hs + (size_t)((t) < 0 ? 0 : ((t) > Ls - 1 ? Ls - 1 : (t))) * D))
+#pragma unroll
+    for (int k = 0; k < W; ++k) win[k] = POOL_LD(t0 - HALF + k);
+    float S[8];
+#pragma unroll
+    for (int e = 0; e < 8; ++e) S[e] = 0.f;
+#pragma unroll
+    for (int k = 0; k < 2 * HALF; ++k) { const int tt = t0 - HALF + k; const float m = (tt >= 0 && tt < Ls) ? 1.f : 0.f; float f[8]; bf8_to_f(win[k], f);
+#pragma unroll
+        for (int e = 0; e < 8; ++e) S[e] += m * f[e]; }
+    for (int tb = t0; tb < t0 + nrows; tb += 8) {
+        v4u nw[8];
+#pragma unroll
+        for (int j = 0; j < 8; ++j) nw[j] = (tb + 8 < t0 + nrows) ? POOL_LD(tb + 8 + HALF + j) : win[0];
+        __builtin_amdgcn_sched_barrier(0);
+#pragma unroll
+        for (int i = 0; i < 8; ++i) { const int t = tb + i;
+            const int lo = t - HALF > 0 ? t - HALF : 0, hi = t + HALF < Ls ? t + HALF : Ls; const float rc = 1.0f / (float)(hi - lo);
+            float c[8]; bf8_to_f(win[HALF + i], c);
+            v4u o; o.x = cvtpk(S[0] * rc - c[0], S[1] * rc - c[1]); o.y = cvtpk(S[2] * rc - c[2], S[3] * rc - c[3]); o.z = cvtpk(S[4] * rc - c[4], S[5] * rc - c[5]); o.w = cvtpk(S[6] * rc - c[6], S[7] * rc - c[7]);
+            *(GAS v4u*)(Ps + (size_t)t * D) = o;
+            const float ma = (t + HALF < Ls) ? 1.f : 0.f, ms = (t - HALF >= 0) ? 1.f : 0.f; float fa[8], fs[8]; bf8_to_f(win[2 * HALF + i], fa); bf8_to_f(win[i], fs);
+#pragma unroll
+            for (int e = 0; e < 8; ++e) S[e] += ma * fa[e] - ms * fs[e]; }
+        __builtin_amdgcn_sched_barrier(0);
+#pragma unroll
+        for (int k = 0; k < 2 * HALF; ++k) win[k] = win[k + 8];
+#pragma unroll
+        for (int j = 0; j < 8; ++j) win[2 * HALF + j] = nw[j];
+    }
+#undef POOL_LD
+}
+__device__ __forceinline__ void pool_run(int lane, cgb16* H, gb16* P, int task, int roff, int nrows) {
+    const int g = task & 3, r0 = (task >> 2) * 32 + roff;
+    const int s0 = r0 < ML ? (r0 & ~(SEQ - 1)) : ML + ((r0 - ML) & ~(CTXL - 1)), Ls = r0 < ML ? SEQ : CTXL, t0 = r0 - s0;
+    cgb16* Hs = H + (size_t)s0 * D + g * 512 + 8 * lane; gb16* Ps = P + (size_t)s0 * D + g * 512 + 8 * lane;
+    if (g == 0) pool_task<1>(Hs, Ps, t0, Ls, nrows); else if (g == 1) pool_task<2>(Hs, Ps, t0, Ls, nrows); else if (g == 2) pool_task<4>(Hs, Ps, t0, Ls, nrows); else pool_task<8>(Hs, Ps, t0, Ls, nrows);
+}
 __device__ __forceinline__ void pool_phase(Frame& F, int M, cgb16* H, gb16* P) {
-    const int NGW = F.G * NWAVES, gw = F.vcu * NWAVES + F.wave, ntask = (M / 32) * 4;
-    for (int task = gw; task < ntask; task += NGW) {
-        const int g = task & 3, r0 = (task >> 2) * 32;
-        const int s0 = r0 < ML ? (r0 & ~(SEQ - 1)) : ML + ((r0 - ML) & ~(CTXL - 1)), Ls = r0 < ML ? SEQ : CTXL, t0 = r0 - s0, half = 1 << g;
-        cgb16* Hs = H + (size_t)s0 * D + g * 512 + 8 * F.lane; gb16* Ps = P + (size_t)s0 * D + g * 512 + 8 * F.lane;
-        float S[8];
-#pragma unroll
-        for (int e = 0; e < 8; ++e) S[e] = 0.f;
-        {
-            v4u w[16];
-#pragma unroll
-            for (int i = 0; i < 16; ++i) { int tt = t0 - half + i; tt = tt < 0 ? 0 : (tt > Ls - 1 ? Ls - 1 : tt); w[i] = *(const GAS v4u*)(Hs + (size_t)tt * D); }
-#pragma unroll
-            for (int i = 0; i < 16; ++i) { const int tt = t0 - half + i; const float m = (i < 2 * half && tt >= 0 && tt < Ls) ? 1.f : 0.f; float f[8]; bf8_to_f(w[i], f);
-#pragma unroll
-                for (int e = 0; e < 8; ++e) S[e] += m * f[e]; }
-        }
-        for (int tb = t0; tb < t0 + 32; tb += 8) {
-            v4u vc[8], va[8], vs[8];
-#pragma unroll
-            for (int i = 0; i < 8; ++i) { const int t = tb + i; const int ta = t + half > Ls - 1 ? Ls - 1 : t + half, ts = t - half < 0 ? 0 : t - half;
-                vc[i] = *(const GAS v4u*)(Hs + (size_t)t * D); va[i] = *(const GAS v4u*)(Hs + (size_t)ta * D); vs[i] = *(const GAS v4u*)(Hs + (size_t)ts * D); }
-#pragma unroll
-            for (int i = 0; i < 8; ++i) { const int t = tb + i;
-                const int lo = t - half > 0 ? t - half : 0, hi = t + half < Ls ? t + half : Ls; const float rc = 1.0f / (float)(hi - lo);
-                float c[8]; bf8_to_f(vc[i], c);
-                v4u o; o.x = cvtpk(S[0] * rc - c[0], S[1] * rc - c[1]); o.y = cvtpk(S[2] * rc - c[2], S[3] * rc - c[3]); o.z = cvtpk(S[4] * rc - c[4], S[5] * rc - c[5]); o.w = cvtpk(S[6] * rc - c[6], S[7] * rc - c[7]);
-                *(GAS v4u*)(Ps + (size_t)t * D) = o;
-                const float ma = (t + half < Ls) ? 1.f : 0.f, ms = (t - half >= 0) ? 1.f : 0.f; float fa[8], fs[8]; bf8_to_f(va[i], fa); bf8_to_f(vs[i], fs);
-#pragma unroll
-                for (int e = 0; e < 8; ++e) S[e] += ma * fa[e] - ms * fs[e]; }
-        }
-    }
+    const int NGW = F.G * NWAVES, gw = F.vcu * NWAVES + F.wave, ntask = (M / 32) * 4, nfull = (ntask / NGW) * NGW;
+    for (int task = gw; task < nfull; task += NGW) pool_run(F.lane, H, P, task, 0, 32);
+    for (int q = gw; q < (ntask - nfull) * 4; q += NGW) pool_run(F.lane, H, P, nfull + (q >> 2), 8 * (q & 3), 8);
 }
 
 namespace att {
@@ -719,6 +765,7 @@
 static_assert(ATT_LDS <= LDSCTL_OFF, "attention LDS");
 __device__ __forceinline__ int crow(int i, int h) { return (i & 3) + 8 * (i >> 2) + 4 * h; }
 #define ATT_BAR() asm volatile("s_waitcnt lgkmcnt(0)\n\ts_barrier" ::: "memory")
+#define ATT_DEFER 16.0f
 #define MFMA32(a, b, c) __builtin_amdgcn_mfma_f32_32x32x16_bf16((a), (b), (c), 0, 0, 0)
 __device__ __forceinline__ void att_s(f32x16 (&s)[2][2], const LAS unsigned char* kb_, const LAS unsigned char* qs, int r, int h) {
 #pragma unroll
@@ -788,7 +835,7 @@
         for (int i = 3; i < 15; i += 2) { ra = fmaxf(fmaxf(ra, s[0][qb][i]), s[0][qb][i + 1]); rb = fmaxf(fmaxf(rb, s[1][qb][i]), s[1][qb][i + 1]); }
         float rm = fmaxf(fmaxf(ra, rb), fmaxf(s[0][qb][15], s[1][qb][15]));
         rm = fmaxf(rm, __shfl_xor(rm, 32));
-        mn[qb] = fmaxf(mx[qb], rm); grow = grow || (mn[qb] > mx[qb]);
+        mn[qb] = fmaxf(mx[qb], rm); grow = grow || (mn[qb] > mx[qb] + ATT_DEFER);
     }
     if (__any(grow)) {
 #pragma unroll
@@ -797,12 +844,19 @@
             for (int db = 0; db < 2; ++db)
 #pragma unroll
                 for (int i = 0; i < 16; ++i) o[db][qb][i] *= alpha; }
+    }
+    if (__any(mx[0] != 0.f || mx[1] != 0.f)) {
+#pragma unroll
+        for (int qb = 0; qb < 2; ++qb)
+#pragma unroll
+            for (int i = 0; i < 16; ++i) { s[0][qb][i] -= mx[qb]; s[1][qb][i] -= mx[qb]; }
     }
 #pragma unroll
     for (int qb = 0; qb < 2; ++qb) {
         float rs0 = 0.f, rs1 = 0.f;
 #pragma unroll
-        for (int i = 0; i < 16; ++i) { const float p0 = __builtin_amdgcn_exp2f(s[0][qb][i] - mx[qb]), p1 = __builtin_amdgcn_exp2f(s[1][qb][i] - mx[qb]); rs0 += p0; rs1 += p1; s[0][qb][i] = p0; s[1][qb][i] = p1; }
+        for (int i = 0; i < 16; ++i) { const float p0 = __builtin_amdgcn_exp2f(s[0][qb][i]), p1 = __builtin_amdgcn_exp2f(s[1][qb][i]); rs0 += p0; asm("" : "+v"(rs0)); rs1 += p1; asm("" : "+v"(rs1));
+            s[0][qb][i] = p0; s[1][qb][i] = p1; }
         l[qb] += rs0 + rs1;
     }
 #pragma unroll
@@ -828,11 +882,11 @@
         v4u qv[8];
 #pragma unroll
         for (int it = 0; it < 8; ++it) qv[it] = __builtin_nontemporal_load((const GAS v4u*)(Q + (size_t)(qrow0 + (lane >> 3) + 8 * it) * D + head * HD + (lane & 7) * 8));
-        kreg = ATT_LOADK(0);
+        const v4u k0 = ATT_LOADK(0); kreg = ATT_LOADK(1); vreg = ATT_LOADV(0);
+        __builtin_amdgcn_sched_barrier(0);
 #pragma unroll
         for (int it = 0; it < 8; ++it) *(LAS v4u*)(qs + ((lane >> 3) + 8 * it) * QPITCH + (lane & 7) * 16) = qv[it];
-        ATT_WRK(0, kreg);
-        kreg = ATT_LOADK(1); vreg = ATT_LOADV(0);
+        ATT_WRK(0, k0);
     }
     f32x16 o[2][2];
 #pragma unroll
@@ -842,7 +896,8 @@
 #pragma unroll
             for (int i = 0; i < 16; ++i) o[a][b][i] = 0.f;
     const float snk = sinks[head] * 1.4426950408889634f;
-    float mx[2] = {snk, snk}, l[2] = {h == 0 ? 1.f : 0.f, h == 0 ? 1.f : 0.f};
+    const float l0 = h == 0 ? __builtin_amdgcn_exp2f(snk) : 0.f;
+    float mx[2] = {0.f, 0.f}, l[2] = {l0, l0};
     bf16x8 pf[2][2][2];
     f32x16 s[2][2];
     ATT_BAR();
@@ -914,10 +969,8 @@
     int nfill = 0;
     int fill_l = 1;
     { Frame F; FRAME_INIT(F); p0_prologue(F, args); }
+    SEAM();
     { Frame F; FRAME_INIT(F); cgf32* ada = WSP(cgf32*, WS_ADA);
-        if (F.tid == 0) { unsigned* bar_ = (unsigned*)((GAS unsigned*)(F.ws + WS_CTL) + CW_BAR); unsigned* f_ = (unsigned*)((GAS unsigned*)(F.ws + WS_CTL) + CW_ADA0);
-            XB_SPIN(xb_ld(f_) < (unsigned)(2 * D / 256), bar_); __builtin_amdgcn_fence(__ATOMIC_ACQUIRE, "agent"); }
-        __syncthreads();
         thin_phase<false>(F, MT, ThinIO{GIN(0), GIN(2), nullptr, nullptr, nullptr, nullptr, nullptr, nullptr, WSP(gb16*, WS_H), false, false, true}, ThinVec{nullptr, nullptr, ada + 1 * D, ada + 0 * D, GIN(6)}); }
     SEAM();
 
@@ -930,7 +983,7 @@
             } else {
                 { Frame F; FRAME_INIT(F); const int l = s >> 1;
                     pg8::Gemm g{WSP(cgb16*, WS_H), WSP(cgb16*, WS_WQKV) + (size_t)(l >> 1) * NQKV * D, MT, NQKV, D, D, D, 0, 0}; pg8::StaticOrder S; S.init(MT, NQKV, F.G, F.bx, WGM_QKV);
-                    pg8::EpiQKV E{WSP(gb16*, WS_Q), WSP(gb16*, WS_K), WSP(gb16*, WS_V), WSP(cgf32*, WS_ROPE), ML, MT / 64};
+                    pg8::EpiQKV E{WSP(gb16*, WS_Q), WSP(gb16*, WS_K), WSP(gb16*, WS_V), WSP(cgf32*, WS_ROPE), ML, MT / 64, F.lds + pg8::STAGE_BYTES};
                     pg8::gemm_phase<pg8::EpiQKV, pg8::StaticOrder>(F.lds, F.tid, g, S, E); }
                 SEAM_F();
                 { Frame F; FRAME_INIT(F); const int l = s >> 1;
@@ -948,7 +1001,7 @@
             pg8::Gemm gp; cgf32* cscale = nullptr;
             if (s & 1) gp = pg8::Gemm{WSP(cgb16*, WS_ACT), WSP(cgb16*, WS_WD) + (size_t)l * D * DFF, Mx, D, DFF, DFF, DFF, 0, 0};
             else if (s & 2) gp = pg8::Gemm{WSP(cgb16*, WS_O), WSP(cgb16*, WS_WO) + (size_t)(l >> 1) * D * D, Mx, D, D, D, D, 0, 0};
-            else { gp = pg8::Gemm{WSP(cgb16*, WS_P), WSP(cgb16*, WS_WP) + (size_t)(l >> 1) * D * 512, MT, D, 512, D, 512, 2, 512}; cscale = GIN(11) + (l >> 1) * D; }
+            else { gp = pg8::Gemm{WSP(cgb16*, WS_P), WSP(cgb16*, WS_WP) + (size_t)(l >> 1) * D * 512, MT, D, 512, D, 512, 2, 512}; }
             const int nparts = (gp.M > ML) ? 3 : 1, Gh = (F.G & 1) ? F.G : F.G / 2;
             for (int part = 0; part < nparts; ++part) {
                 pg8::Gemm gq = gp; pg8::StaticOrder S; gb16* Op = WSP(gb16*, WS_Y);
```

New measurement: 10.83 ms. No clear change (-1.4%).
